# Kernel optimization log

Measured on AMD Instinct MI355X. Metric: run time of the kernel, lower is better.

The kernel has to match this reference:

```python
"""Two-layer bidirectional hybrid encoder trunk.

Layer 0 (even): pre-RMSNorm -> one combined input projection whose columns are split between
  A) order-2 Hyena gated long convolution (two-sided implicit filters, FFT convolution) and
  B) bidirectional multi-scale retention (RetNet chunkwise-recurrent form, one scan per direction);
  outputs concatenated -> one output projection -> residual; then pre-RMSNorm -> PEER expert retrieval -> residual.
Layer 1 (odd): pre-RMSNorm -> one combined input projection split between
  C) 2-D neighbourhood attention on the 64-wide token grid with a learned 2-D relative position bias and
  D) dilated sliding-window attention, three (window, dilation) branches merged by softmax-denominator weights;
  outputs concatenated -> one output projection -> residual; then pre-RMSNorm -> PEER -> residual.

Inputs: x (BATCH, SEQ, D_MODEL) float32 plus the learned parameters built in setup_inputs().
Output: (BATCH, SEQ, D_MODEL).
"""
import math
import jax
import jax.numpy as jnp
from jax import lax

D_MODEL = 1024
BATCH = 8
SEQ = 2048
DEPTH = 2

HEAD_DIM = 64
MIX_WIDTH = D_MODEL
GROUP_WIDTH = MIX_WIDTH // 2
EPS = 1e-6
NEG = -1e30
ROPE_THETA = 10000.0

HY_CHANNELS = GROUP_WIDTH
HY_ORDER = 2
HY_IN = (HY_ORDER + 1) * HY_CHANNELS
HY_SHORT = 3
HY_EMB = 33
HY_BANDS = (HY_EMB - 1) // 2
HY_FILTER_HIDDEN = 64
HY_FAST_DECAY = 0.3
HY_SLOW_DECAY = 1.5
HY_DECAY_TARGET = 1e-2
HY_MAX_DECAY = math.log(HY_DECAY_TARGET) / HY_FAST_DECAY
HY_MIN_DECAY = math.log(HY_DECAY_TARGET) / HY_SLOW_DECAY
HY_MOD_SHIFT = 0.05

RET_HEADS = GROUP_WIDTH // HEAD_DIM
RET_CHUNK = 128
EVEN_IN = HY_IN + 4 * GROUP_WIDTH

GRID_W = 64
NA_HEADS = GROUP_WIDTH // HEAD_DIM
NA_ROWS = 8
NA_COLS = 16

DIL_HEADS = GROUP_WIDTH // HEAD_DIM
DIL_BRANCHES = ((128, 1), (512, 4), (2048, 16))
ODD_IN = 3 * NA_HEADS * HEAD_DIM + 3 * DIL_HEADS * HEAD_DIM

PEER_HEADS = 8
PEER_KEYS = 128
PEER_EXPERTS = PEER_KEYS * PEER_KEYS
PEER_DK = 128
PEER_TOPK = 16
PEER_BLOCK = 128

N_EVEN = (DEPTH + 1) // 2
N_ODD = DEPTH // 2


F32 = jnp.float32


def _rms_norm(x, gain):
    xf = x.astype(F32)
    y = xf * lax.rsqrt(jnp.mean(xf * xf, axis=-1, keepdims=True) + EPS)
    return (y * gain.astype(F32)).astype(x.dtype)


def _head_rms(t, gain):
    t = t.astype(F32)
    return t * lax.rsqrt(jnp.mean(t * t, axis=-1, keepdims=True) + EPS) * gain.astype(F32)


def _rope(t):
    S, hd = t.shape[1], t.shape[-1]
    inv = ROPE_THETA ** (-jnp.arange(0, hd, 2, dtype=F32) / hd)
    ang = jnp.arange(S, dtype=F32)[:, None] * inv[None, :]
    cos = jnp.cos(ang)[None, :, None, :]
    sin = jnp.sin(ang)[None, :, None, :]
    t1, t2 = jnp.split(t.astype(F32), 2, axis=-1)
    return jnp.concatenate([t1 * cos - t2 * sin, t2 * cos + t1 * sin], axis=-1)


def _hyena_filters(L, fw1, fb1, fw2, fb2, fw3, fb3, fw_out, freq):
    '''Implicit two-sided filters for both orders; returns rfft of the circular (2L) filters, (L+1, ORDER, C).'''
    t_norm = jnp.linspace(0.0, 1.0, L, dtype=F32)[:, None]
    w = 2.0 * math.pi * jnp.arange(L, dtype=F32)[:, None] / L
    f = jnp.linspace(1e-4, HY_BANDS - 1, HY_BANDS, dtype=F32)[None, :]
    emb = jnp.concatenate([t_norm, jnp.cos(f * w), -jnp.sin(f * w)], axis=-1)
    fr = freq.astype(F32)
    hdn = jnp.sin(fr * (emb @ fw1.astype(F32) + fb1.astype(F32)))
    hdn = jnp.sin(fr * (hdn @ fw2.astype(F32) + fb2.astype(F32)))
    hdn = jnp.sin(fr * (hdn @ fw3.astype(F32) + fb3.astype(F32)))
    filt = (hdn @ fw_out.astype(F32)).reshape(L, HY_ORDER, 2, HY_CHANNELS)
    deltas = jnp.abs(jnp.linspace(HY_MIN_DECAY, HY_MAX_DECAY, HY_CHANNELS, dtype=F32))
    window = jnp.exp(-t_norm * deltas[None, :]) + HY_MOD_SHIFT
    filt = filt * window[:, None, None, :]
    fwd = filt[:, :, 0]
    bwd = filt[:, :, 1]
    circ = jnp.concatenate([fwd, jnp.zeros_like(fwd[:1]), bwd[:0:-1]], axis=0)
    return jnp.fft.rfft(circ, axis=0)


def _fft_long_conv(z, filt_f, skip):
    L = z.shape[1]
    zf = jnp.fft.rfft(z, n=2 * L, axis=1)
    y = jnp.fft.irfft(zf * filt_f[None], n=2 * L, axis=1)[:, :L]
    return y + z * skip.astype(F32)


def _hyena(u, conv_w, conv_b, fw1, fb1, fw2, fb2, fw3, fb3, fw_out, freq, skip):
    L = u.shape[1]
    up = jnp.pad(u, ((0, 0), (1, 1), (0, 0)))
    cw = conv_w.astype(F32)
    uc = up[:, :-2] * cw[0] + up[:, 1:-1] * cw[1] + up[:, 2:] * cw[2] + conv_b.astype(F32)
    v, x1, x2 = jnp.split(uc, 3, axis=-1)
    filt_f = _hyena_filters(L, fw1, fb1, fw2, fb2, fw3, fb3, fw_out, freq)
    z = x1 * _fft_long_conv(v, filt_f[:, 0], skip[0])
    return x2 * _fft_long_conv(z, filt_f[:, 1], skip[1])


def _retention_scan(q, k, v, log_g, strict):
    '''One-direction chunkwise retention: sum_{m<=n (or m<n)} gamma^(n-m) (q_n.k_m) v_m. q,k,v: (B,H,S,d).'''
    B, H, S, dk = q.shape
    dv = v.shape[-1]
    C = RET_CHUNK
    n = S // C
    qc = q.reshape(B, H, n, C, dk)
    kc = k.reshape(B, H, n, C, dk)
    vc = v.reshape(B, H, n, C, dv)
    pos = jnp.arange(C, dtype=F32)
    lg = log_g[:, None]
    diff = pos[:, None] - pos[None, :]
    keep = (diff > 0) if strict else (diff >= 0)
    dmat = jnp.where(keep[None], jnp.exp(lg[:, :, None] * jnp.maximum(diff, 0.0)[None]), 0.0)
    scores = jnp.einsum('bhncd,bhnkd->bhnck', qc, kc) * dmat[None, :, None]
    y_intra = jnp.einsum('bhnck,bhnke->bhnce', scores, vc)
    k_dec = jnp.exp(lg * (C - 1 - pos))
    q_dec = jnp.exp(lg * (pos + 1))
    kv = jnp.einsum('bhncd,bhnce->nbhde', kc * k_dec[None, :, None, :, None], vc)
    chunk_decay = jnp.exp(lg[:, 0] * C)[None, :, None, None]

    def step(state, kv_i):
        return state * chunk_decay + kv_i, state

    _, prev = lax.scan(step, jnp.zeros((B, H, dk, dv), F32), kv)
    y_cross = jnp.einsum('bhncd,nbhde->bhnce', qc * q_dec[None, :, None, :, None], prev)
    return (y_intra + y_cross).reshape(B, H, S, dv)


def _retention(r_in, log_decay_param, gn_gain):
    B, S, _ = r_in.shape
    rq, rk, rv, rg = jnp.split(r_in, 4, axis=-1)
    shp = (B, S, RET_HEADS, HEAD_DIM)
    q = _rope(rq.reshape(shp)).transpose(0, 2, 1, 3)
    k = (_rope(rk.reshape(shp)) * HEAD_DIM ** -0.5).transpose(0, 2, 1, 3)
    v = rv.reshape(shp).transpose(0, 2, 1, 3)
    log_g = -jnp.exp(log_decay_param.astype(F32))
    y_fwd = _retention_scan(q, k, v, log_g[0], False)
    rev = lambda t: t[:, :, ::-1]
    y_bwd = rev(_retention_scan(rev(q), rev(k), rev(v), log_g[1], True))
    y = (y_fwd + y_bwd).transpose(0, 2, 1, 3)
    y = y * lax.rsqrt(jnp.mean(y * y, axis=-1, keepdims=True) + EPS)
    y = y.reshape(B, S, GROUP_WIDTH) * gn_gain.astype(F32)
    return jax.nn.silu(rg) * y


def _neighbourhood_attention(q, k, v, rpb):
    B, S, H, hd = q.shape
    rows = S // GRID_W
    kh = min(NA_ROWS, rows)
    r = jnp.arange(rows)
    row_idx = jnp.clip(r - kh // 2, 0, rows - kh)[:, None] + jnp.arange(kh)[None, :]
    c = jnp.arange(GRID_W)
    c0 = jnp.clip(c - NA_COLS // 2, 0, GRID_W - NA_COLS)
    col_valid = (c[None, :] >= c0[:, None]) & (c[None, :] < c0[:, None] + NA_COLS)
    col_off = jnp.clip(c[None, :] - c[:, None] + NA_COLS - 1, 0, 2 * NA_COLS - 2)
    row_off = row_idx - r[:, None] + NA_ROWS - 1
    qg = q.reshape(B, rows, GRID_W, H, hd)
    kb = k.reshape(B, rows, GRID_W, H, hd)[:, row_idx]
    vb = v.reshape(B, rows, GRID_W, H, hd)[:, row_idx]
    s = jnp.einsum('brqhd,brkchd->bhrqkc', qg, kb)
    bias = rpb.astype(F32)[:, row_off[:, None, :, None], col_off[None, :, None, :]]
    s = jnp.where(col_valid[:, None, :], s + bias[None], NEG)
    p = jax.nn.softmax(s, axis=(-2, -1))
    o = jnp.einsum('bhrqkc,brkchd->brqhd', p, vb)
    return o.reshape(B, S, H, hd)


def _band_attention(q, k, v, radius):
    '''q,k,v: (N, L, hd); query i attends keys j with |i-j| <= radius. Returns out (N,L,hd), log-sum-exp (N,L).'''
    N, L, hd = q.shape
    blk = radius
    nb = -(-L // blk)
    pad = nb * blk - L
    qb = jnp.pad(q, ((0, 0), (0, pad), (0, 0))).reshape(N, nb, blk, hd)
    kp = jnp.pad(k, ((0, 0), (blk, blk + pad), (0, 0))).reshape(N, nb + 2, blk, hd)
    vp = jnp.pad(v, ((0, 0), (blk, blk + pad), (0, 0))).reshape(N, nb + 2, blk, hd)
    kb = jnp.concatenate([kp[:, :-2], kp[:, 1:-1], kp[:, 2:]], axis=2)
    vb = jnp.concatenate([vp[:, :-2], vp[:, 1:-1], vp[:, 2:]], axis=2)
    qi = (jnp.arange(nb)[:, None] * blk + jnp.arange(blk)[None, :])[:, :, None]
    kj = (jnp.arange(nb)[:, None] * blk - blk + jnp.arange(3 * blk)[None, :])[:, None, :]
    valid = (jnp.abs(kj - qi) <= radius) & (kj >= 0) & (kj < L)
    s = jnp.where(valid[None], jnp.einsum('nbqd,nbkd->nbqk', qb, kb), NEG)
    m = jnp.max(s, axis=-1, keepdims=True)
    p = jnp.exp(s - m)
    den = jnp.sum(p, axis=-1, keepdims=True)
    o = jnp.einsum('nbqk,nbkd->nbqd', p, vb) / den
    lse = (m + jnp.log(den))[..., 0]
    return o.reshape(N, nb * blk, hd)[:, :L], lse.reshape(N, nb * blk)[:, :L]


def _dilated_attention(q, k, v):
    B, S, H, hd = q.shape
    outs, lses = [], []
    for window, dil in DIL_BRANCHES:
        Ls = S // dil

        def to_sub(t, Ls=Ls, dil=dil):
            return t.reshape(B, Ls, dil, H, hd).transpose(0, 2, 3, 1, 4).reshape(B * dil * H, Ls, hd)

        o, lse = _band_attention(to_sub(q), to_sub(k), to_sub(v), window // (2 * dil))
        outs.append(o.reshape(B, dil, H, Ls, hd).transpose(0, 3, 1, 2, 4).reshape(B, S, H, hd))
        lses.append(lse.reshape(B, dil, H, Ls).transpose(0, 3, 1, 2).reshape(B, S, H))
    wts = jax.nn.softmax(jnp.stack(lses), axis=0)
    return jnp.sum(wts[..., None] * jnp.stack(outs), axis=0)


def _peer(xn, w_q, sub_keys, u, v):
    B, S, D = xn.shape
    T = B * S
    xt = xn.reshape(T, D)
    q = (xt @ w_q).astype(F32).reshape(T, PEER_HEADS, 2, PEER_DK // 2)
    sc = jnp.einsum('thpd,hpkd->thpk', q, sub_keys.astype(F32))
    s_top, i_top = lax.top_k(sc, PEER_TOPK)
    cand_s = (s_top[:, :, 0, :, None] + s_top[:, :, 1, None, :]).reshape(T, PEER_HEADS, PEER_TOPK * PEER_TOPK)
    cand_i = (i_top[:, :, 0, :, None] * PEER_KEYS + i_top[:, :, 1, None, :]).reshape(T, PEER_HEADS, PEER_TOPK * PEER_TOPK)
    g_s, pick = lax.top_k(cand_s, PEER_TOPK)
    experts = jnp.take_along_axis(cand_i, pick, axis=-1).reshape(T, PEER_HEADS * PEER_TOPK)
    gates = jax.nn.softmax(g_s, axis=-1).reshape(T, PEER_HEADS * PEER_TOPK)
    nblk = T // PEER_BLOCK

    def block(args):
        xb, eb, gb = args
        ub = jnp.take(u, eb, axis=0)
        act = jax.nn.gelu(jnp.einsum('td,tkd->tk', xb, ub).astype(F32)) * gb
        vb = jnp.take(v, eb, axis=0)
        return jnp.einsum('tk,tkd->td', act, vb.astype(F32))

    out = lax.map(block, (xt.reshape(nblk, PEER_BLOCK, D),
                          experts.reshape(nblk, PEER_BLOCK, -1),
                          gates.reshape(nblk, PEER_BLOCK, -1)))
    return out.reshape(B, S, D)


def setup_inputs(seed: int = 0) -> dict:
    key = jax.random.key(seed)
    ks = iter(jax.random.split(key, 32))

    def nrm(shape, std):
        return std * jax.random.normal(next(ks), shape, F32)

    Hf = HY_FILTER_HIDDEN
    ret_init = jnp.log(-jnp.log1p(-jnp.power(2.0, -5.0 - jnp.arange(RET_HEADS, dtype=F32))))
    return {
        'x': nrm((BATCH, SEQ, D_MODEL), 1.0),
        'mix_norm_gain': 1.0 + nrm((DEPTH, D_MODEL), 0.02),
        'ffn_norm_gain': 1.0 + nrm((DEPTH, D_MODEL), 0.02),
        'ev_w_in': nrm((N_EVEN, D_MODEL, EVEN_IN), D_MODEL ** -0.5),
        'ev_w_out': nrm((N_EVEN, MIX_WIDTH, D_MODEL), MIX_WIDTH ** -0.5),
        'hy_conv_w': nrm((N_EVEN, HY_SHORT, HY_IN), HY_SHORT ** -0.5),
        'hy_conv_b': nrm((N_EVEN, HY_IN), 0.02),
        'hy_fw1': nrm((N_EVEN, HY_EMB, Hf), HY_EMB ** -0.5),
        'hy_fb1': nrm((N_EVEN, Hf), 0.1),
        'hy_fw2': nrm((N_EVEN, Hf, Hf), Hf ** -0.5),
        'hy_fb2': nrm((N_EVEN, Hf), 0.1),
        'hy_fw3': nrm((N_EVEN, Hf, Hf), Hf ** -0.5),
        'hy_fb3': nrm((N_EVEN, Hf), 0.1),
        'hy_fw_out': nrm((N_EVEN, Hf, HY_ORDER * 2 * HY_CHANNELS), 0.01),
        'hy_freq': 1.0 + nrm((N_EVEN, Hf), 0.05),
        'hy_skip': nrm((N_EVEN, HY_ORDER, HY_CHANNELS), 1.0),
        'ret_log_decay': ret_init[None, None, :] + nrm((N_EVEN, 2, RET_HEADS), 0.05),
        'ret_gn_gain': 1.0 + nrm((N_EVEN, GROUP_WIDTH), 0.02),
        'od_w_in': nrm((N_ODD, D_MODEL, ODD_IN), D_MODEL ** -0.5),
        'od_w_out': nrm((N_ODD, MIX_WIDTH, D_MODEL), MIX_WIDTH ** -0.5),
        'na_qk_gain': 1.0 + nrm((N_ODD, 2, HEAD_DIM), 0.02),
        'na_rpb': nrm((N_ODD, NA_HEADS, 2 * NA_ROWS - 1, 2 * NA_COLS - 1), 0.05),
        'dil_qk_gain': 1.0 + nrm((N_ODD, 2, HEAD_DIM), 0.02),
        'peer_w_q': nrm((DEPTH, D_MODEL, PEER_HEADS * PEER_DK), D_MODEL ** -0.5),
        'peer_sub_keys': nrm((DEPTH, PEER_HEADS, 2, PEER_KEYS, PEER_DK // 2), (PEER_DK // 2) ** -0.5),
        'peer_u': nrm((DEPTH, PEER_EXPERTS, D_MODEL), D_MODEL ** -0.5),
        'peer_v': nrm((DEPTH, PEER_EXPERTS, D_MODEL), PEER_HEADS ** -0.5),
    }


def reference(x, mix_norm_gain, ffn_norm_gain, ev_w_in, ev_w_out, hy_conv_w, hy_conv_b,
              hy_fw1, hy_fb1, hy_fw2, hy_fb2, hy_fw3, hy_fb3, hy_fw_out, hy_freq, hy_skip,
              ret_log_decay, ret_gn_gain, od_w_in, od_w_out, na_qk_gain, na_rpb, dil_qk_gain,
              peer_w_q, peer_sub_keys, peer_u, peer_v):
    B, S, _ = x.shape
    scale = HEAD_DIM ** -0.5
    for layer in range(DEPTH):
        h = _rms_norm(x, mix_norm_gain[layer])
        if layer % 2 == 0:
            e = layer // 2
            proj = (h @ ev_w_in[e]).astype(F32)
            a_out = _hyena(proj[..., :HY_IN], hy_conv_w[e], hy_conv_b[e], hy_fw1[e], hy_fb1[e],
                           hy_fw2[e], hy_fb2[e], hy_fw3[e], hy_fb3[e], hy_fw_out[e], hy_freq[e], hy_skip[e])
            b_out = _retention(proj[..., HY_IN:], ret_log_decay[e], ret_gn_gain[e])
            mixed = jnp.concatenate([a_out, b_out], axis=-1).astype(x.dtype) @ ev_w_out[e]
        else:
            o = layer // 2
            proj = (h @ od_w_in[o]).astype(F32)
            na_q, na_k, na_v, dl_q, dl_k, dl_v = jnp.split(proj, 6, axis=-1)
            shp = (B, S, NA_HEADS, HEAD_DIM)
            nq = _head_rms(na_q.reshape(shp), na_qk_gain[o, 0]) * scale
            nk = _head_rms(na_k.reshape(shp), na_qk_gain[o, 1])
            c_out = _neighbourhood_attention(nq, nk, na_v.reshape(shp), na_rpb[o])
            dshp = (B, S, DIL_HEADS, HEAD_DIM)
            dq = _rope(_head_rms(dl_q.reshape(dshp), dil_qk_gain[o, 0])) * scale
            dk = _rope(_head_rms(dl_k.reshape(dshp), dil_qk_gain[o, 1]))
            d_out = _dilated_attention(dq, dk, dl_v.reshape(dshp))
            mixed = jnp.concatenate([c_out.reshape(B, S, -1), d_out.reshape(B, S, -1)],
                                    axis=-1).astype(x.dtype) @ od_w_out[o]
        x = x + mixed.astype(x.dtype)
        x = x + _peer(_rms_norm(x, ffn_norm_gain[layer]), peer_w_q[layer], peer_sub_keys[layer],
                      peer_u[layer], peer_v[layer]).astype(x.dtype)
    return x
```

## Files before the change

kernel.hip:

```cpp
#include <hip/hip_runtime.h>
#include <cstdio>
#include <math.h>
#include <stdint.h>

__device__ __forceinline__ int ltid() { int t = threadIdx.x; asm volatile("" : "+v"(t)); return t; }
namespace pg8 {
#define PG8_LAS __attribute__((address_space(3)))
typedef unsigned short bf16_t;
typedef short bf16x8 __attribute__((ext_vector_type(8)));
typedef float f32x4 __attribute__((ext_vector_type(4)));
typedef unsigned u32x4 __attribute__((ext_vector_type(4)));
constexpr int BM = 256, BK = 64, HALF = 128, HTB = HALF * BK * 2  , STAGE_BYTES = 8 * HTB, NXCD = 8, WGM = 4;

__host__ __device__ __forceinline__ int lds_byte(int r, int c) { const int st = (r >> 4) * 2 + (c >> 5), rr = r & 15, cc = c & 31, ob = rr * 64 + cc * 2; return st * 1024 + (ob ^ (((ob >> 9) & 1) << 5)); }
__host__ __device__ __forceinline__ void stage_rc(int b, int& R, int& C) { const int st = b / 1024, sb = b % 1024, swz = sb ^ (((sb >> 9) & 1) << 5); R = (st >> 1) * 16 + swz / 64; C = (st & 1) * 32 + (swz % 64) / 2; }
__host__ __device__ __forceinline__ int perm32(int rho) { const int n = rho >> 4, i = rho & 15; return 8 * (i >> 2) + 4 * n + (i & 3); }

struct Unit { int pm, pn; };
struct Gemm { const bf16_t* A; const bf16_t* Bt; int M, N, K; };

struct StaticOrder {
    int nM, nN, nwg, G, c;
    __host__ __device__ __forceinline__ void init(int M, int N, int G_, int c_) { nM = M / BM; nN = N / BM; nwg = nM * nN; G = G_; c = c_; }
    __host__ __device__ __forceinline__ bool next(int i, Unit& u) const {
        const long L = (long)i * G + c; if (L >= nwg) return false;
        int wgid = (int)L; { const int q = nwg / NXCD, r = nwg % NXCD, xcd = wgid % NXCD, off = wgid / NXCD; wgid = (xcd < r ? xcd * (q + 1) : r * (q + 1) + (xcd - r) * q) + off; }
        const int nig = WGM * nN, gid = wgid / nig, fm = gid * WGM, gsz = (nM - fm) < WGM ? (nM - fm) : WGM;
        u.pm = fm + ((wgid % nig) % gsz); u.pn = (wgid % nig) / gsz; return true;
    }
    __device__ __forceinline__ void a_ready(const Unit&) const {}
    __device__ __forceinline__ void done(const Unit&) const {}
};

__device__ __forceinline__ unsigned cvt_pk_bf16(float lo, float hi) { unsigned r; asm volatile("v_cvt_pk_bf16_f32 %0, %1, %2" : "=v"(r) : "v"(lo), "v"(hi)); return r; }
typedef float f32x2 __attribute__((ext_vector_type(2)));
__device__ __forceinline__ f32x2 gelu_pk(f32x2 v) {
    const f32x2 av = __builtin_elementwise_abs(v), d = av * 0.2316418882f + 1.0f;
    f32x2 t; t.x = __builtin_amdgcn_rcpf(d.x); t.y = __builtin_amdgcn_rcpf(d.y);
    f32x2 q = t * 0.5307027145f + (-0.7265760135f); q = q * t + 0.7107068705f; q = q * t + (-0.142248368f); q = q * t + 0.127414796f; q = q * t;
    const f32x2 s = (v * v) * (-0.72134752044f);
    f32x2 e; e.x = __builtin_amdgcn_exp2f(s.x); e.y = __builtin_amdgcn_exp2f(s.y);
    const f32x2 m = v * (q * e), r = v - m;
    f32x2 o; o.x = v.x < 0.f ? m.x : r.x; o.y = v.y < 0.f ? m.y : r.y; return o;
}

template <int ACT  > struct EpiBf16 {
    static constexpr bool PERM = true, AFTER_DRAIN = false, HEADMAP = false, F8_RECOMP = false; static_assert(ACT == 0 || ACT == 1, "EpiBf16: ACT is 0 (none) or 1 (gelu_pk)");
    bf16_t* O; int ldc; const float* bias; int split_cols; size_t split_stride; float scale0;
    __device__ __forceinline__ void operator()(const f32x4 (&acc)[2][2][4][2], const Unit& u, int wr, int wc, int fr, int fq) const {
        const int row0 = u.pm * BM + wr * 64 + fr; int colt = u.pn * BM; bf16_t* base = O;
        float sc = 1.f; if (split_cols) { const int t = colt / split_cols; base += (size_t)t * split_stride; colt -= t * split_cols; if (t == 0) sc = scale0; }
        const int col0 = colt + wc * 32 + 8 * fq, bcol0 = u.pn * BM + wc * 32 + 8 * fq;
        f32x4 bv[2][2];
#pragma unroll
        for (int bj = 0; bj < 2; ++bj)
#pragma unroll
            for (int n = 0; n < 2; ++n) bv[bj][n] = bias ? *(const f32x4*)(bias + bcol0 + bj * HALF + 4 * n) : (f32x4){0.f, 0.f, 0.f, 0.f};
#pragma unroll
        for (int ai = 0; ai < 2; ++ai)
#pragma unroll
            for (int m = 0; m < 4; ++m) { bf16_t* rowp = base + (size_t)(row0 + ai * HALF + m * 16) * ldc + col0;
#pragma unroll
                for (int bj = 0; bj < 2; ++bj) { f32x4 v0 = acc[ai][bj][m][0] + bv[bj][0], v1 = acc[ai][bj][m][1] + bv[bj][1];
                    if (ACT == 1) { f32x2 a = gelu_pk((f32x2){v0[0], v0[1]}), b = gelu_pk((f32x2){v0[2], v0[3]}), c = gelu_pk((f32x2){v1[0], v1[1]}), d = gelu_pk((f32x2){v1[2], v1[3]});
                        v0 = (f32x4){a.x, a.y, b.x, b.y}; v1 = (f32x4){c.x, c.y, d.x, d.y}; }
                    v0 = v0 * sc; v1 = v1 * sc; u32x4 w; w.x = cvt_pk_bf16(v0[0], v0[1]); w.y = cvt_pk_bf16(v0[2], v0[3]); w.z = cvt_pk_bf16(v1[0], v1[1]); w.w = cvt_pk_bf16(v1[2], v1[3]);
                    *(u32x4*)(rowp + bj * HALF) = w; } }
    }
};

template <bool RBF>
struct EpiResXB {
    static constexpr bool PERM = false, AFTER_DRAIN = false, HEADMAP = false, F8_RECOMP = true;
    const void* R; int ldc; bf16_t* XB; float* rowss; float oscale  ;
    __device__ __forceinline__ void operator()(const f32x4 (&acc)[2][2][4][2], const Unit& u, int wr, int wc, int fr, int fq) const {
        typedef __bf16 bf2v __attribute__((ext_vector_type(2))); typedef float f2v __attribute__((ext_vector_type(2))); typedef unsigned u2v __attribute__((ext_vector_type(2)));
        const int row0 = u.pm * BM + wr * 64 + fr, col0 = u.pn * BM + wc * 32 + 4 * fq;
#pragma unroll
        for (int ai = 0; ai < 2; ++ai)
#pragma unroll
            for (int m = 0; m < 4; ++m) { const int row = row0 + ai * HALF + m * 16; const size_t off = (size_t)row * ldc + col0; float ss = 0.f;
#pragma unroll
                for (int bj = 0; bj < 2; ++bj)
#pragma unroll
                    for (int n = 0; n < 2; ++n) { f32x4 rv;
                        if (RBF) { const u2v rw = *(const u2v*)((const bf16_t*)R + off + bj * HALF + n * 16);
                            rv[0] = __builtin_bit_cast(float, rw.x << 16); rv[1] = __builtin_bit_cast(float, rw.x & 0xffff0000u); rv[2] = __builtin_bit_cast(float, rw.y << 16); rv[3] = __builtin_bit_cast(float, rw.y & 0xffff0000u); }
                        else rv = *(const f32x4*)((const float*)R + off + bj * HALF + n * 16);
                        const f32x4 v = acc[ai][bj][m][n] * oscale + rv;
                        ss += (v[0] * v[0] + v[1] * v[1]) + (v[2] * v[2] + v[3] * v[3]);
                        f2v lo; lo.x = v[0]; lo.y = v[1]; f2v hi; hi.x = v[2]; hi.y = v[3]; u2v w; w.x = __builtin_bit_cast(unsigned, __builtin_convertvector(lo, bf2v)); w.y = __builtin_bit_cast(unsigned, __builtin_convertvector(hi, bf2v));
                        *(u2v*)(XB + off + bj * HALF + n * 16) = w; }
                ss += __shfl_xor(ss, 16); ss += __shfl_xor(ss, 32);
                if (fq == 0) rowss[(size_t)row * 16 + u.pn * 4 + wc] = ss; }
    }
};
struct EpiBf16Row {
    static constexpr bool PERM = true, AFTER_DRAIN = false, HEADMAP = false, F8_RECOMP = false;
    bf16_t* O; int ldc; const float* rowss; float invk, eps;
    __device__ __forceinline__ void operator()(const f32x4 (&acc)[2][2][4][2], const Unit& u, int wr, int wc, int fr, int fq) const {
        const int row0 = u.pm * BM + wr * 64 + fr; const int col0 = u.pn * BM + wc * 32 + 8 * fq;
#pragma unroll
        for (int ai = 0; ai < 2; ++ai)
#pragma unroll
            for (int m = 0; m < 4; ++m) { const int row = row0 + ai * HALF + m * 16; const f32x4* rp = (const f32x4*)(rowss + (size_t)row * 16); const f32x4 p0 = rp[0], p1 = rp[1], p2 = rp[2], p3 = rp[3];
                const float rs = (((p0[0] + p0[1]) + (p0[2] + p0[3])) + ((p1[0] + p1[1]) + (p1[2] + p1[3]))) + (((p2[0] + p2[1]) + (p2[2] + p2[3])) + ((p3[0] + p3[1]) + (p3[2] + p3[3])));
                const float sc = 1.0f / sqrtf(rs * invk + eps); bf16_t* rowp = O + (size_t)row * ldc + col0;
#pragma unroll
                for (int bj = 0; bj < 2; ++bj) { const f32x4 v0 = acc[ai][bj][m][0] * sc, v1 = acc[ai][bj][m][1] * sc;
                    u32x4 w; w.x = cvt_pk_bf16(v0[0], v0[1]); w.y = cvt_pk_bf16(v0[2], v0[3]); w.z = cvt_pk_bf16(v1[0], v1[1]); w.w = cvt_pk_bf16(v1[2], v1[3]);
                    *(u32x4*)(rowp + bj * HALF) = w; } }
    }
};
template <int MODE> struct EpiHead {
    static constexpr bool PERM = true, AFTER_DRAIN = false, HEADMAP = true, F8_RECOMP = false;
    bf16_t* O; int ldc; const float* na_gain; const float* dil_gain; const float* CS  ; int posmask; float eps; float oscale  ;
    __device__ __forceinline__ void operator()(const f32x4 (&acc)[2][2][4][2], const Unit& u, int wr, int wc, int fr, int fq) const {
        const int which = u.pn >> 1;
        bool do_norm, do_rope; float sc; const float* gain = na_gain;
        if (MODE == 0) { do_norm = false; do_rope = which < 2; sc = (which == 1) ? 0.125f : 1.0f; }
        else { do_norm = (which != 2 && which != 5); do_rope = (which == 3 || which == 4); sc = (which == 0 || which == 3) ? 0.125f : 1.0f;
               gain = (which < 2) ? na_gain + which * 64 : dil_gain + (which == 4 ? 64 : 0); }
        const int row0 = u.pm * BM + wr * 64 + fr, col0 = u.pn * BM + wc * 64 + 8 * fq;
        f32x4 gv[2][2];
#pragma unroll
        for (int bj = 0; bj < 2; ++bj)
#pragma unroll
            for (int n = 0; n < 2; ++n) { gv[bj][n] = (f32x4){sc, sc, sc, sc}; if (MODE == 1 && do_norm) gv[bj][n] = *(const f32x4*)(gain + 32 * bj + 8 * fq + 4 * n) * sc; }
#pragma unroll
        for (int ai = 0; ai < 2; ++ai)
#pragma unroll
            for (int m = 0; m < 4; ++m) { const int row = row0 + ai * HALF + m * 16;
                f32x4 v[2][2];
#pragma unroll
                for (int bj = 0; bj < 2; ++bj)
#pragma unroll
                    for (int n = 0; n < 2; ++n) v[bj][n] = acc[ai][bj][m][n] * oscale;
                float r = 1.0f;
                if (MODE == 1 && do_norm) { float ss = 0.f;
#pragma unroll
                    for (int bj = 0; bj < 2; ++bj)
#pragma unroll
                        for (int n = 0; n < 2; ++n) ss += (v[bj][n][0] * v[bj][n][0] + v[bj][n][1] * v[bj][n][1]) + (v[bj][n][2] * v[bj][n][2] + v[bj][n][3] * v[bj][n][3]);
                    ss += __shfl_xor(ss, 16); ss += __shfl_xor(ss, 32); r = 1.0f / sqrtf(ss * (1.0f / 64.0f) + eps); }
#pragma unroll
                for (int bj = 0; bj < 2; ++bj)
#pragma unroll
                    for (int n = 0; n < 2; ++n) v[bj][n] = v[bj][n] * gv[bj][n] * r;
                if (do_rope) { const f32x4* cp = (const f32x4*)(CS + ((size_t)(row & posmask) * 32 + 8 * fq) * 2);
#pragma unroll
                    for (int n = 0; n < 2; ++n) { const f32x4 c01 = cp[2 * n], c23 = cp[2 * n + 1]; const f32x4 a = v[0][n], b = v[1][n];
                        v[0][n][0] = a[0] * c01[0] - b[0] * c01[1]; v[1][n][0] = b[0] * c01[0] + a[0] * c01[1];
                        v[0][n][1] = a[1] * c01[2] - b[1] * c01[3]; v[1][n][1] = b[1] * c01[2] + a[1] * c01[3];
                        v[0][n][2] = a[2] * c23[0] - b[2] * c23[1]; v[1][n][2] = b[2] * c23[0] + a[2] * c23[1];
                        v[0][n][3] = a[3] * c23[2] - b[3] * c23[3]; v[1][n][3] = b[3] * c23[2] + a[3] * c23[3]; } }
                bf16_t* rowp = O + (size_t)row * ldc + col0;
#pragma unroll
                for (int bj = 0; bj < 2; ++bj) { u32x4 w; w.x = cvt_pk_bf16(v[bj][0][0], v[bj][0][1]); w.y = cvt_pk_bf16(v[bj][0][2], v[bj][0][3]); w.z = cvt_pk_bf16(v[bj][1][0], v[bj][1][1]); w.w = cvt_pk_bf16(v[bj][1][2], v[bj][1][3]);
                    *(u32x4*)(rowp + 32 * bj) = w; } }
    }
};
struct EpiF32R {
    static constexpr bool PERM = false, AFTER_DRAIN = false, HEADMAP = false, F8_RECOMP = false;
    float* C; int ldc; const float* R;
    __device__ __forceinline__ void operator()(const f32x4 (&acc)[2][2][4][2], const Unit& u, int wr, int wc, int fr, int fq) const {
        const int row0 = u.pm * BM + wr * 64 + fr, col0 = u.pn * BM + wc * 32 + 4 * fq;
#pragma unroll
        for (int ai = 0; ai < 2; ++ai)
#pragma unroll
            for (int m = 0; m < 4; ++m) { const size_t off = (size_t)(row0 + ai * HALF + m * 16) * ldc + col0;
#pragma unroll
                for (int bj = 0; bj < 2; ++bj)
#pragma unroll
                    for (int n = 0; n < 2; ++n) { f32x4 v = acc[ai][bj][m][n]; if (R) v = v + *(const f32x4*)(R + off + bj * HALF + n * 16); *(f32x4*)(C + off + bj * HALF + n * 16) = v; } }
    }
};

template <class Epi, class Sched, bool ALIGN_EPI = false, bool SP2 = false, bool F8 = false>
__device__ __forceinline__ void gemm_phase(PG8_LAS unsigned char* lds, const Gemm g, const Sched& S, const Epi& E) {
    const int tid = ltid(), wid = __builtin_amdgcn_readfirstlane(tid >> 6), lane = tid & 63, wr = wid >> 2, wc = wid & 3, fr = lane & 15, fq = lane >> 4;
    const int K = g.K, rowb = F8 ? K : 2 * K, nt = rowb / (BK * 2);
    unsigned voffA[2], voffB[2];
#pragma unroll
    for (int i = 0; i < 2; ++i) { int R, C; stage_rc(tid * 16 + i * 8192, R, C); const int Rb = Epi::HEADMAP ? (64 * (R >> 5) + perm32(R & 31)) : (Epi::PERM ? ((R & ~31) + perm32(R & 31)) : R);
        voffA[i] = (unsigned)(R * rowb + 2 * C); voffB[i] = (unsigned)(Rb * rowb + 2 * C); }
    auto voffA_of = [&](int t_, int i_) -> unsigned { asm volatile("" : "+v"(t_)); int R, C; stage_rc(t_ * 16 + i_ * 8192, R, C); return (unsigned)(R * rowb + 2 * C); };
    auto voffB_of = [&](int t_, int i_) -> unsigned { asm volatile("" : "+v"(t_)); int R, C; stage_rc(t_ * 16 + i_ * 8192, R, C); const int Rb = Epi::HEADMAP ? (64 * (R >> 5) + perm32(R & 31)) : (Epi::PERM ? ((R & ~31) + perm32(R & 31)) : R); return (unsigned)(Rb * rowb + 2 * C); };
    (void)voffA_of; (void)voffB_of;
    const size_t kstep = (size_t)(BK * 2);
    const size_t hstep = (size_t)HALF * rowb;
    const size_t tstep = 2 * hstep;
    const size_t bstep = Epi::HEADMAP ? (size_t)32 * rowb : hstep;
    const unsigned ldsw = (unsigned)wid * 1024u;
    const int aoff = F8 ? lds_byte(wr * 64 + fr, fq * 16) : lds_byte(wr * 64 + fr, fq * 8), boff = F8 ? lds_byte(wc * 32 + fr, fq * 16) : lds_byte(wc * 32 + fr, fq * 8);
    constexpr int akst = F8 ? 16 : 1024, bkst = F8 ? 16 : 1024;
#define PG8_SA(b, h) (((b) * 2 + (h)) * HTB)
#define PG8_SB(b, h) ((4 + (b) * 2 + (h)) * HTB)
#define PG8_STAGE(bufoff, gbase, voff) do { _Pragma("unroll") for (int _i = 0; _i < 2; ++_i) \
        { unsigned vo_ = (voff)[_i]; if constexpr (F8 && Epi::F8_RECOMP) vo_ = voff##_of(tid, _i); else if constexpr (F8) asm volatile("" : "+v"(vo_));        \
        __builtin_amdgcn_global_load_lds((const unsigned*)((const char*)(gbase) + vo_), (PG8_LAS unsigned*)(lds + (bufoff) + ldsw + _i * 8192), 16, 0, 0); } } while (0)
#define PG8_LDA(dst, b, h) do { _Pragma("unroll") for (int m = 0; m < 4; ++m) { if constexpr (F8) { const PG8_LAS unsigned char* p_ = lds + PG8_SA(b, h) + aoff + m * 2048; \
        dst##8[m] = *(const PG8_LAS v8i_*)p_; } \
        else { _Pragma("unroll") for (int k = 0; k < 2; ++k) dst[m][k] = *(const PG8_LAS bf16x8*)(lds + PG8_SA(b, h) + aoff + m * 2048 + k * akst); } } } while (0)
#define PG8_LDB(dst, b, h) do { _Pragma("unroll") for (int n = 0; n < 2; ++n) { if constexpr (F8) { const PG8_LAS unsigned char* p_ = lds + PG8_SB(b, h) + boff + n * 2048; \
        dst##8[n] = *(const PG8_LAS v8i_*)p_; } \
        else { _Pragma("unroll") for (int k = 0; k < 2; ++k) dst[n][k] = *(const PG8_LAS bf16x8*)(lds + PG8_SB(b, h) + boff + n * 2048 + k * bkst); } } } while (0)
#define PG8_MMA(ai, bj, At, Bt) do { __builtin_amdgcn_s_setprio(1); _Pragma("unroll") for (int m = 0; m < 4; ++m) _Pragma("unroll") for (int n = 0; n < 2; ++n) { \
        if constexpr (F8) acc[ai][bj][m][n] = __builtin_amdgcn_mfma_scale_f32_16x16x128_f8f6f4(Bt##8[n], At##8[m], acc[ai][bj][m][n], 0, 0, 0, 0, 0, 0); \
        else { _Pragma("unroll") for (int k = 0; k < 2; ++k) acc[ai][bj][m][n] = __builtin_amdgcn_mfma_f32_16x16x32_bf16(Bt[n][k], At[m][k], acc[ai][bj][m][n], 0, 0, 0); } } \
        __builtin_amdgcn_s_setprio(0); } while (0)
#define PG8_WAIT_V(n) asm volatile("s_waitcnt vmcnt(" #n ")" ::: "memory")
#define PG8_WAIT_L(n) asm volatile("s_waitcnt lgkmcnt(" #n ")" ::: "memory")
#define PG8_BAR __builtin_amdgcn_s_barrier()
#define PG8_SCHED __builtin_amdgcn_sched_barrier(0)
    Unit cur, nxt; int ui = 0;
    if (!S.next(0, cur)) return;
    f32x4 acc[2][2][4][2];
#pragma unroll
    for (int a = 0; a < 2; ++a)
#pragma unroll
        for (int b = 0; b < 2; ++b)
#pragma unroll
            for (int m = 0; m < 4; ++m)
#pragma unroll
                for (int n = 0; n < 2; ++n) acc[a][b][m][n] = (f32x4){0.f, 0.f, 0.f, 0.f};
    bf16x8 At[4][2], B0[2][2], B1[2][2];
    typedef int v4i_ __attribute__((ext_vector_type(4))); typedef int v8i_ __attribute__((ext_vector_type(8)));
    v8i_ At8[4], B08[2], B18[2];
    (void)At; (void)B0; (void)B1; (void)At8; (void)B08; (void)B18;
    const char* cA = (const char*)g.A + (size_t)cur.pm * tstep; const char* cB = (const char*)g.Bt + (size_t)cur.pn * tstep;
    S.a_ready(cur);
    if constexpr (SP2) {
        PG8_STAGE(PG8_SB(0, 0), cB, voffB); PG8_STAGE(PG8_SB(0, 1), cB + bstep, voffB); PG8_STAGE(PG8_SA(0, 0), cA, voffA); PG8_STAGE(PG8_SA(0, 1), cA + hstep, voffA);
        if (wr == 1) PG8_BAR;
        PG8_WAIT_V(2); PG8_BAR;
        PG8_STAGE(PG8_SB(1, 0), cB + kstep, voffB); PG8_STAGE(PG8_SA(1, 0), cA + kstep, voffA); PG8_STAGE(PG8_SB(1, 1), cB + bstep + kstep, voffB);
        PG8_WAIT_V(6); PG8_BAR;
    } else {
        PG8_STAGE(PG8_SB(0, 0), cB, voffB); PG8_STAGE(PG8_SA(0, 0), cA, voffA); PG8_STAGE(PG8_SB(0, 1), cB + bstep, voffB); PG8_STAGE(PG8_SA(0, 1), cA + hstep, voffA);
        if (wr == 1) PG8_BAR;
        PG8_WAIT_V(4); PG8_BAR;
        PG8_STAGE(PG8_SB(1, 0), cB + kstep, voffB); PG8_STAGE(PG8_SA(1, 0), cA + kstep, voffA); PG8_STAGE(PG8_SB(1, 1), cB + bstep + kstep, voffB);
        PG8_WAIT_V(6); PG8_BAR;
    }
    for (;;) {
        const bool has_next = S.next(ui + 1, nxt);
        const char* nA = has_next ? (const char*)g.A + (size_t)nxt.pm * tstep : cA; const char* nB = has_next ? (const char*)g.Bt + (size_t)nxt.pn * tstep : cB;
#pragma unroll 1
        for (int t = 0; t < nt; t += 2) {
            const bool last = (t == nt - 2);
            const char* a1 = cA + (size_t)(t + 1) * kstep;
            const char* a2 = last ? nA : cA + (size_t)(t + 2) * kstep; const char* b2 = last ? nB : cB + (size_t)(t + 2) * kstep;
            const char* a3 = a2 + kstep; const char* b3 = b2 + kstep;
            if (last && has_next) S.a_ready(nxt);
            if constexpr (SP2) {
            PG8_LDB(B0, 0, 0); PG8_LDB(B1, 0, 1); PG8_SCHED; PG8_LDA(At, 0, 0); PG8_STAGE(PG8_SA(1, 1), a1 + hstep, voffA);
            PG8_WAIT_V(8); PG8_WAIT_L(0); PG8_BAR; PG8_MMA(0, 0, At, B0); PG8_MMA(0, 1, At, B1); PG8_BAR; PG8_SCHED;
            PG8_LDA(At, 0, 1); PG8_STAGE(PG8_SB(0, 0), b2, voffB); PG8_STAGE(PG8_SB(0, 1), b2 + bstep, voffB); PG8_STAGE(PG8_SA(0, 0), a2, voffA);
            PG8_WAIT_V(8); PG8_WAIT_L(0); PG8_BAR; PG8_MMA(1, 0, At, B0); PG8_MMA(1, 1, At, B1); PG8_BAR; PG8_SCHED;
            PG8_LDB(B0, 1, 0); PG8_LDB(B1, 1, 1); PG8_SCHED; PG8_LDA(At, 1, 0); PG8_STAGE(PG8_SA(0, 1), a2 + hstep, voffA);
            PG8_WAIT_V(8); PG8_WAIT_L(0); PG8_BAR; PG8_MMA(0, 0, At, B0); PG8_MMA(0, 1, At, B1); PG8_BAR; PG8_SCHED;
            PG8_LDA(At, 1, 1); PG8_STAGE(PG8_SB(1, 0), b3, voffB); PG8_STAGE(PG8_SB(1, 1), b3 + bstep, voffB); PG8_STAGE(PG8_SA(1, 0), a3, voffA);
            PG8_WAIT_V(8); PG8_WAIT_L(0); PG8_BAR; PG8_MMA(1, 0, At, B0); PG8_MMA(1, 1, At, B1); PG8_BAR; PG8_SCHED;
            } else {
            PG8_LDB(B0, 0, 0); PG8_SCHED; PG8_LDA(At, 0, 0); PG8_STAGE(PG8_SA(1, 1), a1 + hstep, voffA);
            PG8_WAIT_L(8); PG8_BAR; PG8_WAIT_L(0); PG8_MMA(0, 0, At, B0); PG8_BAR; PG8_SCHED;
            PG8_LDB(B1, 0, 1); PG8_STAGE(PG8_SB(0, 0), b2, voffB);
            PG8_BAR; PG8_WAIT_L(0); PG8_MMA(0, 1, At, B1); PG8_BAR;
            PG8_LDA(At, 0, 1); PG8_STAGE(PG8_SA(0, 0), a2, voffA);
            PG8_BAR; PG8_WAIT_L(0); PG8_MMA(1, 0, At, B0); PG8_BAR; PG8_SCHED;
            PG8_STAGE(PG8_SB(0, 1), b2 + bstep, voffB);
            PG8_WAIT_V(6); PG8_BAR; PG8_MMA(1, 1, At, B1); PG8_BAR;
            PG8_LDB(B0, 1, 0); PG8_SCHED; PG8_LDA(At, 1, 0); PG8_STAGE(PG8_SA(0, 1), a2 + hstep, voffA);
            PG8_WAIT_L(8); PG8_BAR; PG8_WAIT_L(0); PG8_MMA(0, 0, At, B0); PG8_BAR; PG8_SCHED;
            PG8_LDB(B1, 1, 1); PG8_STAGE(PG8_SB(1, 0), b3, voffB);
            PG8_BAR; PG8_WAIT_L(0); PG8_MMA(0, 1, At, B1); PG8_BAR;
            PG8_LDA(At, 1, 1); PG8_STAGE(PG8_SA(1, 0), a3, voffA);
            PG8_BAR; PG8_WAIT_L(0); PG8_MMA(1, 0, At, B0); PG8_BAR; PG8_SCHED;
            PG8_STAGE(PG8_SB(1, 1), b3 + bstep, voffB);
            PG8_WAIT_V(6); PG8_BAR; PG8_MMA(1, 1, At, B1); PG8_BAR;
            }
        }
        if constexpr (ALIGN_EPI) { if (wr == 0) PG8_BAR; }
        if constexpr (!Epi::AFTER_DRAIN) { const int l2_ = ltid() & 63; E(acc, cur, wr, wc, l2_ & 15, l2_ >> 4); S.done(cur); }
        if (!has_next) break;
#pragma unroll
        for (int a = 0; a < 2; ++a)
#pragma unroll
            for (int b = 0; b < 2; ++b)
#pragma unroll
                for (int m = 0; m < 4; ++m)
#pragma unroll
                    for (int n = 0; n < 2; ++n) acc[a][b][m][n] = (f32x4){0.f, 0.f, 0.f, 0.f};
        cur = nxt; cA = nA; cB = nB; ++ui;
        if constexpr (ALIGN_EPI) { if (wr == 1) PG8_BAR; }
    }
    PG8_WAIT_V(0);
    if constexpr (!ALIGN_EPI) { if (wr == 0) PG8_BAR; }
    PG8_BAR;
    if constexpr (Epi::AFTER_DRAIN) { E.fused(acc, cur, wr, wc, fr, fq, lds, wid, lane); S.done(cur); }
#undef PG8_SA
#undef PG8_SB
#undef PG8_STAGE
#undef PG8_LDA
#undef PG8_LDB
#undef PG8_MMA
#undef PG8_WAIT_V
#undef PG8_WAIT_L
#undef PG8_BAR
#undef PG8_SCHED
}
}

namespace {
constexpr int NB = 8, S = 2048, D = 1024, T = NB * S;
constexpr int EVEN_IN = 3584, ODD_IN = 3072, HY_IN = 1536, HYC = 512;
constexpr float EPS = 1e-6f;
#define LAS __attribute__((address_space(3)))
typedef unsigned short bf16;
typedef unsigned v4u __attribute__((ext_vector_type(4)));
constexpr int LDS_BYTES = 147456;
__device__ __forceinline__ unsigned f2bf(float f) { unsigned u = __builtin_bit_cast(unsigned, f); return (u + 0x7fffu + ((u >> 16) & 1u)) >> 16; }
__device__ __forceinline__ unsigned pk2(float lo, float hi) { return f2bf(lo) | (f2bf(hi) << 16); }
typedef __bf16 bf2_t_ __attribute__((ext_vector_type(2)));
typedef float f32x2_t_ __attribute__((ext_vector_type(2)));
__device__ __forceinline__ unsigned pkbf(float lo, float hi) { f32x2_t_ v; v.x = lo; v.y = hi; return __builtin_bit_cast(unsigned, __builtin_convertvector(v, bf2_t_)); }
__device__ __forceinline__ float bf2f(unsigned short b) { return __builtin_bit_cast(float, (unsigned)b << 16); }
__device__ __forceinline__ float bflo(unsigned w) { return __builtin_bit_cast(float, w << 16); }
__device__ __forceinline__ float bfhi(unsigned w) { return __builtin_bit_cast(float, w & 0xffff0000u); }
__device__ __forceinline__ float4 ld4bf(const unsigned short* p) { const uint2 w = *(const uint2*)p; return make_float4(bflo(w.x), bfhi(w.x), bflo(w.y), bfhi(w.y)); }

constexpr float W8_SCALE = 32.0f;
__device__ __forceinline__ unsigned pk4_fp8(float a, float b, float c, float d) { int w = 0; w = __builtin_amdgcn_cvt_pk_fp8_f32(a, b, w, false); w = __builtin_amdgcn_cvt_pk_fp8_f32(c, d, w, true); return (unsigned)w; }
__device__ __forceinline__ float wave_sum(float v) {
#pragma unroll
    for (int o = 1; o < 64; o <<= 1) v += __shfl_xor(v, o);
    return v;
}

__device__ __forceinline__ void k_rmsnorm(int vb, int tid, const float* x, const float* __restrict__ gain, float* y, unsigned short* yb) {
    const int row = vb * 4 + (tid >> 6), lane = tid & 63;
    const float4* xr = (const float4*)(x + (size_t)row * D);
    const float4* g4 = (const float4*)gain;
    float4 v[4]; float s = 0.f;
#pragma unroll
    for (int j = 0; j < 4; ++j) { v[j] = xr[lane + 64 * j]; s += v[j].x * v[j].x + v[j].y * v[j].y + v[j].z * v[j].z + v[j].w * v[j].w; }
    s = wave_sum(s);
    const float r = 1.0f / sqrtf(s * (1.0f / D) + EPS);
#pragma unroll
    for (int j = 0; j < 4; ++j) { const float4 g = g4[lane + 64 * j]; float4 o; o.x = v[j].x * r * g.x; o.y = v[j].y * r * g.y; o.z = v[j].z * r * g.z; o.w = v[j].w * r * g.w;
        if (y) ((float4*)(y + (size_t)row * D))[lane + 64 * j] = o;
        if (yb) { uint2 w; w.x = pk2(o.x, o.y); w.y = pk2(o.z, o.w); ((uint2*)(yb + (size_t)row * D))[lane + 64 * j] = w; } }
}


typedef short bf16x8 __attribute__((ext_vector_type(8)));
typedef float f32x16 __attribute__((ext_vector_type(16)));
typedef unsigned u32x4 __attribute__((ext_vector_type(4)));
typedef unsigned u32x2 __attribute__((ext_vector_type(2)));
typedef __bf16 bf16x2_t __attribute__((ext_vector_type(2)));
typedef float f32x2_t __attribute__((ext_vector_type(2)));
__device__ __forceinline__ float max3f(float a, float b, float c) { return fmaxf(fmaxf(a, b), c); }
__device__ __forceinline__ int f2sort(float f) { const int b = __float_as_int(f); return b ^ ((b >> 31) & 0x7fffffff); }
__device__ __forceinline__ float sort2f(int k) { return __int_as_float(k ^ ((k >> 31) & 0x7fffffff)); }
__device__ __forceinline__ void ce_desc(int& a, int& b) { const int hi = a > b ? a : b, lo = a > b ? b : a; a = hi; b = lo; }
template <int N> __device__ __forceinline__ void bitonic_sort_desc(int (&a)[N]) {
#pragma unroll
    for (int k = 2; k <= N; k <<= 1)
#pragma unroll
        for (int j = k >> 1; j >= 1; j >>= 1)
#pragma unroll
            for (int i = 0; i < N; ++i) { const int l = i ^ j; if (l > i) { if ((i & k) == 0) ce_desc(a[i], a[l]); else ce_desc(a[l], a[i]); } }
}
__device__ __forceinline__ void top16_merge(int (&a)[16], const int (&b)[16]) {
#pragma unroll
    for (int i = 0; i < 16; ++i) a[i] = a[i] > b[15 - i] ? a[i] : b[15 - i];
#pragma unroll
    for (int j = 8; j >= 1; j >>= 1)
#pragma unroll
        for (int i = 0; i < 16; ++i) { const int l = i ^ j; if (l > i) ce_desc(a[i], a[l]); }
}
template <bool QLDS>
__device__ __forceinline__ void peer_select_unit(const unsigned short* Qb, const unsigned short* SKB, int tt, int h, int lane, LAS float* scr, unsigned short* EXPo, float* GATEo) {
    const int r32 = lane & 31, hh = lane >> 5;
    const int t = tt * 32 + r32;
    bf16x8 qpre[2][4];
    if (QLDS) {
#pragma unroll
        for (int p = 0; p < 2; ++p)
#pragma unroll
            for (int ks = 0; ks < 4; ++ks) qpre[p][ks] = *(const LAS bf16x8*)((const LAS unsigned char*)scr + r32 * 256 + (((p * 8 + ks * 2 + hh) ^ (r32 & 15)) * 16));
    }
#pragma unroll 1
    for (int p = 0; p < 2; ++p) {
        f32x16 acc[4];
#pragma unroll
        for (int kt = 0; kt < 4; ++kt)
#pragma unroll
            for (int i = 0; i < 16; ++i) acc[kt][i] = 0.f;
        bf16x8 qf[4];
#pragma unroll
        for (int ks = 0; ks < 4; ++ks) { if (QLDS) qf[ks] = p ? qpre[1][ks] : qpre[0][ks]; else qf[ks] = *(const bf16x8*)(Qb + (size_t)t * D + h * 128 + p * 64 + ks * 16 + hh * 8); }
#pragma unroll
        for (int kt = 0; kt < 4; ++kt)
#pragma unroll
            for (int ks = 0; ks < 4; ++ks) {
                const bf16x8 kf = *(const bf16x8*)(SKB + ((size_t)((h * 2 + p) * 128 + kt * 32 + r32)) * 64 + ks * 16 + hh * 8);
                acc[kt] = __builtin_amdgcn_mfma_f32_32x32x16_bf16(kf, qf[ks], acc[kt], 0, 0, 0);
            }
        int g[4][16];
#pragma unroll
        for (int kt = 0; kt < 4; ++kt)
#pragma unroll
            for (int i = 0; i < 16; ++i) {
                const unsigned key = (unsigned)(kt * 32 + (i & 3) + 8 * (i >> 2)) + 4u * (unsigned)hh;
                const float av = acc[kt][i];
                g[kt][i] = f2sort(__uint_as_float((__float_as_uint(av) & ~127u) | key));
            }
#pragma unroll
        for (int kt = 0; kt < 4; ++kt) bitonic_sort_desc(g[kt]);
        top16_merge(g[0], g[1]); top16_merge(g[2], g[3]); top16_merge(g[0], g[2]);
        int pb[16];
#pragma unroll
        for (int i = 0; i < 16; ++i) pb[i] = __shfl_xor(g[0][i], 32);
        top16_merge(g[0], pb);
#pragma unroll
        for (int i = 0; i < 16; ++i) scr[(p * 16 + i) * 64 + lane] = sort2f(g[0][i]);
    }
    float ta[16], tb[16];
#pragma unroll
    for (int i = 0; i < 16; ++i) { ta[i] = scr[i * 64 + lane]; tb[i] = scr[(16 + i) * 64 + lane]; }
    int cand[32];
#pragma unroll
    for (int i = 25; i < 32; ++i) cand[i] = (int)0x80000000;
    {
        int c = 0;
#pragma unroll
        for (int a = 0; a < 16; ++a)
#pragma unroll
            for (int bq = 0; bq < 16; ++bq) {
                if ((a + 1) * (bq + 1) <= 16) {
                    const float sum = ta[a] + tb[bq];
                    const int packed = f2sort(__uint_as_float((__float_as_uint(sum) & ~255u) | (unsigned)(a * 16 + bq)));
                    if ((c & 1) == 0) cand[c >> 1] = packed;
                    else cand[c >> 1] = hh ? packed : cand[c >> 1];
                    ++c;
                }
            }
    }
    bitonic_sort_desc(cand);
    int top[16], pb2[16];
#pragma unroll
    for (int i = 0; i < 16; ++i) { top[i] = cand[i]; pb2[i] = __shfl_xor(cand[i], 32); }
    top16_merge(top, pb2);
    if (hh == 0) {
        float gs[16]; unsigned es[16];
#pragma unroll
        for (int i = 0; i < 16; ++i) {
            const float gv = sort2f(top[i]); const unsigned bits = __float_as_uint(gv);
            const unsigned ka = __float_as_uint(scr[((bits >> 4) & 15u) * 64 + lane]) & 127u, kb = __float_as_uint(scr[(16 + (bits & 15u)) * 64 + lane]) & 127u;
            gs[i] = gv; es[i] = ka * 128u + kb;
        }
        float sm = 0.f; const float g0 = gs[0];
#pragma unroll
        for (int i = 0; i < 16; ++i) { gs[i] = __expf(gs[i] - g0); sm += gs[i]; }
        const float inv = 1.0f / sm;
        u32x4* eo = (u32x4*)(EXPo + (size_t)t * 128 + h * 16);
        u32x4 w0, w1;
        w0.x = es[0] | (es[1] << 16); w0.y = es[2] | (es[3] << 16); w0.z = es[4] | (es[5] << 16); w0.w = es[6] | (es[7] << 16);
        w1.x = es[8] | (es[9] << 16); w1.y = es[10] | (es[11] << 16); w1.z = es[12] | (es[13] << 16); w1.w = es[14] | (es[15] << 16);
        eo[0] = w0; eo[1] = w1;
        float4* go = (float4*)(GATEo + (size_t)t * 128 + h * 16);
#pragma unroll
        for (int i = 0; i < 4; ++i) go[i] = make_float4(gs[4 * i] * inv, gs[4 * i + 1] * inv, gs[4 * i + 2] * inv, gs[4 * i + 3] * inv);
    }
}

struct EpiQSel {
    static constexpr bool PERM = true, AFTER_DRAIN = true, HEADMAP = false, F8_RECOMP = true;
    const float* rowss; float invk, eps; const unsigned short* SKB; unsigned short* EXPo; float* GATEo;
    __device__ __forceinline__ void operator()(const pg8::f32x4 (&)[2][2][4][2], const pg8::Unit&, int, int, int, int) const {}
    __device__ __forceinline__ void fused(const pg8::f32x4 (&acc)[2][2][4][2], const pg8::Unit& u, int wr, int wc, int fr, int fq, PG8_LAS unsigned char* lds, int wid, int lane) const {
#pragma unroll
        for (int ai = 0; ai < 2; ++ai)
#pragma unroll
            for (int m = 0; m < 4; ++m) { const int row = ai * 128 + wr * 64 + m * 16 + fr; const pg8::f32x4* rp = (const pg8::f32x4*)(rowss + (size_t)(u.pm * 256 + row) * 16); const pg8::f32x4 p0 = rp[0], p1 = rp[1], p2 = rp[2], p3 = rp[3];
                const float rs = (((p0[0] + p0[1]) + (p0[2] + p0[3])) + ((p1[0] + p1[1]) + (p1[2] + p1[3]))) + (((p2[0] + p2[1]) + (p2[2] + p2[3])) + ((p3[0] + p3[1]) + (p3[2] + p3[3])));
                const float sc = 1.0f / sqrtf(rs * invk + eps); const int rr = row & 31;
#pragma unroll
                for (int bj = 0; bj < 2; ++bj) { const pg8::f32x4 v0 = acc[ai][bj][m][0] * sc, v1 = acc[ai][bj][m][1] * sc;
                    pg8::u32x4 w; w.x = pg8::cvt_pk_bf16(v0[0], v0[1]); w.y = pg8::cvt_pk_bf16(v0[2], v0[3]); w.z = pg8::cvt_pk_bf16(v1[0], v1[1]); w.w = pg8::cvt_pk_bf16(v1[2], v1[3]);
                    *(PG8_LAS pg8::u32x4*)(lds + (bj * 8 + (row >> 5)) * 8192 + rr * 256 + (((4 * wc + fq) ^ (rr & 15)) * 16)) = w; } }
        __syncthreads();
#pragma unroll 1
        for (int hs = 0; hs < 2; ++hs) peer_select_unit<true>(nullptr, SKB, u.pm * 8 + wid, 2 * u.pn + hs, lane, (LAS float*)(lds + (hs * 8 + wid) * 8192), EXPo, GATEo);
        __syncthreads();
    }
};
struct OneUnit {
    pg8::Unit u0;
    __device__ __forceinline__ bool next(int k, pg8::Unit& u) const { if (k != 0) return false; u = u0; return true; }
    __device__ __forceinline__ void a_ready(const pg8::Unit&) const {}
    __device__ __forceinline__ void done(const pg8::Unit&) const {}
};

constexpr float U8_SCALE = 45.0f, V8_SCALE = 4.0f;
__device__ __forceinline__ float dot2bf(unsigned a, bf16x2_t b, float c) { return __builtin_amdgcn_fdot2_f32_bf16(__builtin_bit_cast(bf16x2_t, a), b, c, false); }
__device__ __forceinline__ unsigned pk8_fp4(float4 a, float4 b, float sc) {
    unsigned w = 0u;
    w = __builtin_amdgcn_cvt_scalef32_pk_fp4_f32(w, a.x * sc, a.y * sc, 1.0f, 0); w = __builtin_amdgcn_cvt_scalef32_pk_fp4_f32(w, a.z * sc, a.w * sc, 1.0f, 1);
    w = __builtin_amdgcn_cvt_scalef32_pk_fp4_f32(w, b.x * sc, b.y * sc, 1.0f, 2); w = __builtin_amdgcn_cvt_scalef32_pk_fp4_f32(w, b.z * sc, b.w * sc, 1.0f, 3);
    return w; }
__device__ __forceinline__ void peer_gather_token(const unsigned short* XNb, const float* rowss, const unsigned char* U8, const unsigned char* V8, const unsigned short* EXPi, const float* GATEi, float* XS, const float* ngain, unsigned short* Hn, int t, int lane, LAS float* scr) {
    asm volatile("" : "+v"(lane));
    const int eg = lane >> 3, seg = lane & 7;
    LAS float* wact = scr;
    const unsigned idw = ((const unsigned*)(EXPi + (size_t)t * 128))[lane];
    const float gt_e = GATEi[(size_t)t * 128 + 2 * lane], gt_o = GATEi[(size_t)t * 128 + 2 * lane + 1];
    float rs_;
    { const float4* rp = (const float4*)(rowss + (size_t)t * 16); const float4 p0 = rp[0], p1 = rp[1], p2 = rp[2], p3 = rp[3];
      rs_ = (((p0.x + p0.y) + (p0.z + p0.w)) + ((p1.x + p1.y) + (p1.z + p1.w))) + (((p2.x + p2.y) + (p2.z + p2.w)) + ((p3.x + p3.y) + (p3.z + p3.w))); }
    const float xsc = (1.0f / sqrtf(rs_ * (1.0f / D) + EPS)) * (1.0f / U8_SCALE);
    u32x4 xr[4][4];
#pragma unroll
    for (int i = 0; i < 4; ++i) { const unsigned short* xp = XNb + (size_t)t * D + (i * 8 + seg) * 32;
#pragma unroll
        for (int q = 0; q < 4; ++q) xr[i][q] = *(const u32x4*)(xp + 8 * q); }
    auto gid = [&](int g) -> unsigned { const unsigned w = (unsigned)__shfl((int)idw, g * 4 + (eg >> 1)); return (eg & 1) ? (w >> 16) : (w & 0xffffu); };
    auto load_u = [&](unsigned e, u32x4 (&uu)[4]) { const unsigned char* ur = U8 + (size_t)e * (D / 2) + seg * 16;
#pragma unroll
        for (int i = 0; i < 4; ++i) uu[i] = *(const u32x4*)(ur + i * 128); };
    auto dot_u = [&](int g, unsigned e, const u32x4 (&uu)[4]) {
        float s0 = 0.f, s1 = 0.f;
#pragma unroll
        for (int i = 0; i < 4; ++i) {
            const unsigned w[4] = {uu[i].x, uu[i].y, uu[i].z, uu[i].w};
#pragma unroll
            for (int k = 0; k < 4; ++k) {
                const unsigned xw[4] = {xr[i][k].x, xr[i][k].y, xr[i][k].z, xr[i][k].w};
                s0 = dot2bf(xw[0], __builtin_amdgcn_cvt_scalef32_pk_bf16_fp4(w[k], 1.0f, 0), s0);
                s1 = dot2bf(xw[1], __builtin_amdgcn_cvt_scalef32_pk_bf16_fp4(w[k], 1.0f, 1), s1);
                s0 = dot2bf(xw[2], __builtin_amdgcn_cvt_scalef32_pk_bf16_fp4(w[k], 1.0f, 2), s0);
                s1 = dot2bf(xw[3], __builtin_amdgcn_cvt_scalef32_pk_bf16_fp4(w[k], 1.0f, 3), s1);
            }
        }
        float s = (s0 + s1) * xsc;
        s += __shfl_xor(s, 1); s += __shfl_xor(s, 2); s += __shfl_xor(s, 4);
        const float gate_e = __shfl(gt_e, g * 4 + (eg >> 1)), gate_o = __shfl(gt_o, g * 4 + (eg >> 1));
        const float gate = (eg & 1) ? gate_o : gate_e;
        const float ge = 0.5f * s * (1.0f + tanhf(0.7978845608028654f * (s + 0.044715f * s * s * s)));
        if (seg == 0) wact[g * 8 + eg] = ge * gate * (1.0f / V8_SCALE); };
    LAS unsigned short* ids16 = (LAS unsigned short*)(scr + 128);
    ((LAS unsigned*)(scr + 128))[lane] = idw;
    float acc[16];
#pragma unroll
    for (int i = 0; i < 16; ++i) acc[i] = 0.f;
    auto load_v = [&](int g, u32x2 (&vv)[8]) {
#pragma unroll
        for (int j = 0; j < 8; ++j) { const unsigned e = ids16[g * 8 + j]; vv[j] = *(const u32x2*)(V8 + (size_t)e * (D / 2) + lane * 8); } };
    auto fma_v = [&](int g, const u32x2 (&vv)[8]) {
#pragma unroll
        for (int j = 0; j < 8; ++j) {
            __builtin_amdgcn_sched_barrier(0);
            const float a = wact[g * 8 + j];
            const unsigned w[2] = {vv[j].x, vv[j].y};
#pragma unroll
            for (int k = 0; k < 2; ++k) {
                const f32x2_t e0 = __builtin_amdgcn_cvt_scalef32_pk_f32_fp4(w[k], 1.0f, 0), e1 = __builtin_amdgcn_cvt_scalef32_pk_f32_fp4(w[k], 1.0f, 1);
                const f32x2_t e2 = __builtin_amdgcn_cvt_scalef32_pk_f32_fp4(w[k], 1.0f, 2), e3 = __builtin_amdgcn_cvt_scalef32_pk_f32_fp4(w[k], 1.0f, 3);
                acc[8 * k + 0] = fmaf(a, e0.x, acc[8 * k + 0]); acc[8 * k + 1] = fmaf(a, e0.y, acc[8 * k + 1]); acc[8 * k + 2] = fmaf(a, e1.x, acc[8 * k + 2]); acc[8 * k + 3] = fmaf(a, e1.y, acc[8 * k + 3]);
                acc[8 * k + 4] = fmaf(a, e2.x, acc[8 * k + 4]); acc[8 * k + 5] = fmaf(a, e2.y, acc[8 * k + 5]); acc[8 * k + 6] = fmaf(a, e3.x, acc[8 * k + 6]); acc[8 * k + 7] = fmaf(a, e3.y, acc[8 * k + 7]);
            }
        } };
    {
        u32x4 uA[4], uB[4]; u32x2 vA[8], vB[8]; unsigned eA = gid(0), eB;
        load_u(eA, uA);
#pragma unroll 1
        for (int g = 0; g < 16; g += 2) {
            eB = gid(g + 1); load_u(eB, uB);
            load_v(g, vA);
            dot_u(g, eA, uA);
            if (g > 0) fma_v(g - 1, vB);
            if (g + 2 < 16) { eA = gid(g + 2); load_u(eA, uA); }
            load_v(g + 1, vB);
            dot_u(g + 1, eB, uB);
            fma_v(g, vA);
        }
        fma_v(15, vB);
    }
    float ss = 0.f;
    { const u32x4* bp = (const u32x4*)(XNb + (size_t)t * D + lane * 16); const u32x4 b0 = bp[0], b1 = bp[1];
      const unsigned bw[8] = {b0.x, b0.y, b0.z, b0.w, b1.x, b1.y, b1.z, b1.w};
#pragma unroll
      for (int q = 0; q < 8; ++q) { acc[2 * q] += bflo(bw[q]); acc[2 * q + 1] += bfhi(bw[q]); } }
#pragma unroll
    for (int q = 0; q < 16; ++q) ss = fmaf(acc[q], acc[q], ss);
    if (!Hn) {
        float4* o = (float4*)(XS + (size_t)t * D + lane * 16);
#pragma unroll
        for (int q = 0; q < 4; ++q) o[q] = make_float4(acc[4 * q], acc[4 * q + 1], acc[4 * q + 2], acc[4 * q + 3]);
    } else {
        u32x4 x0, x1;
        x0.x = pkbf(acc[0], acc[1]); x0.y = pkbf(acc[2], acc[3]); x0.z = pkbf(acc[4], acc[5]); x0.w = pkbf(acc[6], acc[7]);
        x1.x = pkbf(acc[8], acc[9]); x1.y = pkbf(acc[10], acc[11]); x1.z = pkbf(acc[12], acc[13]); x1.w = pkbf(acc[14], acc[15]);
        u32x4* xo = (u32x4*)(const_cast<unsigned short*>(XNb) + (size_t)t * D + lane * 16); xo[0] = x0; xo[1] = x1;
    }
    if (Hn) {
        ss = wave_sum(ss);
        const float rn = 1.0f / sqrtf(ss * (1.0f / D) + EPS);
        const float4* g4 = (const float4*)(ngain + lane * 16);
        const float4 ga = g4[0], gb = g4[1], gc = g4[2], gd = g4[3];
        u32x4 w0;
        w0.x = pk4_fp8(acc[0] * rn * ga.x, acc[1] * rn * ga.y, acc[2] * rn * ga.z, acc[3] * rn * ga.w); w0.y = pk4_fp8(acc[4] * rn * gb.x, acc[5] * rn * gb.y, acc[6] * rn * gb.z, acc[7] * rn * gb.w);
        w0.z = pk4_fp8(acc[8] * rn * gc.x, acc[9] * rn * gc.y, acc[10] * rn * gc.z, acc[11] * rn * gc.w); w0.w = pk4_fp8(acc[12] * rn * gd.x, acc[13] * rn * gd.y, acc[14] * rn * gd.z, acc[15] * rn * gd.w);
        *(u32x4*)((unsigned char*)Hn + (size_t)t * D + lane * 16) = w0;
    }
}


template <int MODE>
__device__ __forceinline__ void head_prep_task(int task, unsigned short* base, const float* na_gain, const float* dil_gain, const float2* CS) {
    const int h = task & 7, t = (task >> 3) & (T - 1), which = __builtin_amdgcn_readfirstlane(task >> 17);
    unsigned short* p;
    bool do_rope, do_scale; const float* gain = nullptr;
    if (MODE == 0) { p = base + (size_t)t * 2048 + which * 512 + h * 64; do_rope = true; do_scale = (which == 1); }
    else { const int colbase = (which == 0 ? 0 : which == 1 ? 512 : which == 2 ? 1536 : 2048); p = base + (size_t)t * ODD_IN + colbase + h * 64;
           do_rope = which >= 2; do_scale = (which == 0 || which == 2); gain = (which < 2) ? na_gain + which * 64 : dil_gain + (which - 2) * 64; }
    u32x4 w[8];
#pragma unroll
    for (int i = 0; i < 8; ++i) w[i] = ((const u32x4*)p)[i];
    float v[64];
#pragma unroll
    for (int i = 0; i < 8; ++i) { v[8 * i] = bflo(w[i].x); v[8 * i + 1] = bfhi(w[i].x); v[8 * i + 2] = bflo(w[i].y); v[8 * i + 3] = bfhi(w[i].y);
        v[8 * i + 4] = bflo(w[i].z); v[8 * i + 5] = bfhi(w[i].z); v[8 * i + 6] = bflo(w[i].w); v[8 * i + 7] = bfhi(w[i].w); }
    if (MODE == 1) {
        float ss = 0.f;
#pragma unroll
        for (int i = 0; i < 64; ++i) ss = fmaf(v[i], v[i], ss);
        const float r = 1.0f / sqrtf(ss * (1.0f / 64.0f) + EPS);
#pragma unroll
        for (int i = 0; i < 64; ++i) v[i] = v[i] * r * gain[i];
    }
    if (do_rope) {
        const float4* cp = (const float4*)(CS + (size_t)(t & (S - 1)) * 32);
#pragma unroll
        for (int i = 0; i < 16; ++i) { const float4 c2 = cp[i];
            const float a0 = v[2 * i], b0 = v[2 * i + 32], a1 = v[2 * i + 1], b1 = v[2 * i + 33];
            v[2 * i] = a0 * c2.x - b0 * c2.y; v[2 * i + 32] = b0 * c2.x + a0 * c2.y;
            v[2 * i + 1] = a1 * c2.z - b1 * c2.w; v[2 * i + 33] = b1 * c2.z + a1 * c2.w; }
    }
    const float sc = do_scale ? 0.125f : 1.0f;
#pragma unroll
    for (int i = 0; i < 8; ++i) { u32x4 o; o.x = pkbf(v[8 * i] * sc, v[8 * i + 1] * sc); o.y = pkbf(v[8 * i + 2] * sc, v[8 * i + 3] * sc); o.z = pkbf(v[8 * i + 4] * sc, v[8 * i + 5] * sc); o.w = pkbf(v[8 * i + 6] * sc, v[8 * i + 7] * sc);
        ((u32x4*)p)[i] = o; }
}


__device__ __forceinline__ void hy_filters_item(int item, float* smem  , const float* fw1, const float* fb1, const float* fw2, const float* fb2, const float* fw3, const float* fb3,
                                                const float* fw_out, const float* freq, unsigned short* GFf, unsigned short* GFb) {
    const int tid = ltid(), l0 = item * 8;
    float* emb = smem; float* h1 = smem + 8 * 40; float* h2 = h1 + 512; float* h3 = h2 + 512;
    if (tid < 8 * 33) {
        const int pp = tid / 33, k = tid % 33, l = l0 + pp;
        float e;
        if (k == 0) e = (float)l / (float)(S - 1);
        else {
            const int j = (k - 1) & 15;
            const float f = 1e-4f + (float)j * ((15.0f - 1e-4f) / 15.0f);
            const float w = 6.283185307179586f * (float)l / (float)S;
            const float a = f * w;
            e = (k <= 16) ? cosf(a) : -sinf(a);
        }
        emb[pp * 40 + k] = e;
    }
    __syncthreads();
    const int pp = tid >> 6, j = tid & 63;
    { float s = fb1[j];
#pragma unroll 11
      for (int i = 0; i < 33; ++i) s += emb[pp * 40 + i] * fw1[i * 64 + j];
      h1[pp * 64 + j] = sinf(freq[j] * s); }
    __syncthreads();
    { float s = fb2[j];
#pragma unroll 16
      for (int i = 0; i < 64; ++i) s += h1[pp * 64 + i] * fw2[i * 64 + j];
      h2[pp * 64 + j] = sinf(freq[j] * s); }
    __syncthreads();
    { float s = fb3[j];
#pragma unroll 16
      for (int i = 0; i < 64; ++i) s += h2[pp * 64 + i] * fw3[i * 64 + j];
      h3[pp * 64 + j] = sinf(freq[j] * s); }
    __syncthreads();
    const float MAXD = logf(1e-2f) / 0.3f, MIND = logf(1e-2f) / 1.5f;
#pragma unroll 1
    for (int col = tid; col < 2048; col += 512) {
        float acc[8];
#pragma unroll
        for (int q = 0; q < 8; ++q) acc[q] = 0.f;
#pragma unroll 1
        for (int i0 = 0; i0 < 64; i0 += 32) {
            float wv[32];
#pragma unroll
            for (int i = 0; i < 32; ++i) wv[i] = fw_out[(i0 + i) * 2048 + col];
#pragma unroll
            for (int i = 0; i < 32; ++i)
#pragma unroll
                for (int q = 0; q < 8; ++q) acc[q] = fmaf(h3[q * 64 + i0 + i], wv[i], acc[q]);
        }
        const int o = col >> 10, d = (col >> 9) & 1, c = col & 511;
        const float delta = fabsf(MIND + (float)c * ((MAXD - MIND) / 511.0f));
#pragma unroll
        for (int q = 0; q < 8; ++q) { const float tn = (float)(l0 + q) / (float)(S - 1); acc[q] *= expf(-tn * delta) + 0.05f; }
        v4u w; w.x = pk2(acc[0], acc[1]); w.y = pk2(acc[2], acc[3]); w.z = pk2(acc[4], acc[5]); w.w = pk2(acc[6], acc[7]);
        unsigned short* dst = (d ? GFb : GFf) + ((size_t)o * HYC + c) * S + l0;
        *(v4u*)dst = w;
    }
    __syncthreads();
}

constexpr int P0_NFW = 3;
__device__ __forceinline__ void hy_filters_wave(int item, int cw, int lane, LAS float* scr, const float* fw1, const float* fb1, const float* fw2, const float* fb2, const float* fw3, const float* fb3,
                                                const float* fw_out, const float* freq, unsigned short* GFf, unsigned short* GFb) {
    asm volatile("" : "+v"(lane));
    const int l0 = item * 8;
    LAS float* emb = scr; LAS float* h1 = scr + 320; LAS float* h2 = h1 + 512; LAS float* h3 = h2 + 512;
    if (lane < 33) {
#pragma unroll
        for (int pp = 0; pp < 8; ++pp) { const int l = l0 + pp; float e;
            if (lane == 0) e = (float)l / (float)(S - 1);
            else { const int j = (lane - 1) & 15; const float f = 1e-4f + (float)j * ((15.0f - 1e-4f) / 15.0f); const float w = 6.283185307179586f * (float)l / (float)S; const float a = f * w;
                   e = (lane <= 16) ? cosf(a) : -sinf(a); }
            emb[pp * 40 + lane] = e; }
    }
    __builtin_amdgcn_wave_barrier();
    const float fq = freq[lane];
    { float wv[33];
#pragma unroll
      for (int i = 0; i < 33; ++i) wv[i] = fw1[i * 64 + lane];
      const float bb = fb1[lane];
#pragma unroll 1
      for (int pp = 0; pp < 8; ++pp) { float s = bb;
#pragma unroll
          for (int i = 0; i < 33; ++i) s = fmaf(emb[pp * 40 + i], wv[i], s);
          h1[pp * 64 + lane] = sinf(fq * s); } }
    __builtin_amdgcn_wave_barrier();
    { float wv[64];
#pragma unroll
      for (int i = 0; i < 64; ++i) wv[i] = fw2[i * 64 + lane];
      const float bb = fb2[lane];
#pragma unroll 1
      for (int pp = 0; pp < 8; ++pp) { float s = bb;
#pragma unroll
          for (int i = 0; i < 64; ++i) s = fmaf(h1[pp * 64 + i], wv[i], s);
          h2[pp * 64 + lane] = sinf(fq * s); } }
    __builtin_amdgcn_wave_barrier();
    { float wv[64];
#pragma unroll
      for (int i = 0; i < 64; ++i) wv[i] = fw3[i * 64 + lane];
      const float bb = fb3[lane];
#pragma unroll 1
      for (int pp = 0; pp < 8; ++pp) { float s = bb;
#pragma unroll
          for (int i = 0; i < 64; ++i) s = fmaf(h2[pp * 64 + i], wv[i], s);
          h3[pp * 64 + lane] = sinf(fq * s); } }
    __builtin_amdgcn_wave_barrier();
    const float MAXD = logf(1e-2f) / 0.3f, MIND = logf(1e-2f) / 1.5f;
#pragma unroll 1
    for (int col = cw * 64 + lane; col < 2048; col += P0_NFW * 64) {
        float acc[8];
#pragma unroll
        for (int q = 0; q < 8; ++q) acc[q] = 0.f;
#pragma unroll 1
        for (int i0 = 0; i0 < 64; i0 += 32) {
            float wv[32];
#pragma unroll
            for (int i = 0; i < 32; ++i) wv[i] = fw_out[(i0 + i) * 2048 + col];
#pragma unroll
            for (int i = 0; i < 32; ++i)
#pragma unroll
                for (int q = 0; q < 8; ++q) acc[q] = fmaf(h3[q * 64 + i0 + i], wv[i], acc[q]);
        }
        const int o = col >> 10, d = (col >> 9) & 1, c = col & 511;
        const float delta = fabsf(MIND + (float)c * ((MAXD - MIND) / 511.0f));
#pragma unroll
        for (int q = 0; q < 8; ++q) { const float tn = (float)(l0 + q) / (float)(S - 1); acc[q] *= expf(-tn * delta) + 0.05f; }
        v4u w; w.x = pk2(acc[0], acc[1]); w.y = pk2(acc[2], acc[3]); w.z = pk2(acc[4], acc[5]); w.w = pk2(acc[6], acc[7]);
        unsigned short* dst = (d ? GFb : GFf) + ((size_t)o * HYC + c) * S + l0;
        *(v4u*)dst = w;
    }
}

constexpr int HY_ROWV = 2056;
constexpr int HY_VZ_BYTES = 16 * HY_ROWV * 2;
constexpr int HY_GSTRIDE = 8224;
constexpr int HY_GCH = 4 * HY_GSTRIDE;
constexpr int HY_GC_OFF = HY_VZ_BYTES;
constexpr int HY_ZP_OFF = HY_GC_OFF + 2 * HY_GCH;
static_assert(HY_ZP_OFF + 64 <= 147456, "hyena LDS map");

__device__ __forceinline__ void hy_short4(const unsigned short* row, int n0, float w0, float w1, float w2, float bias, float (&o)[4]) {
    const uint2 w = *(const uint2*)(row + n0);
    const float e0 = bflo(w.x), e1 = bfhi(w.x), e2 = bflo(w.y), e3 = bfhi(w.y);
    const float pvl = bf2f(row[n0 > 0 ? n0 - 1 : 0]), nxl = bf2f(row[(n0 + 4 < S) ? n0 + 4 : S - 1]);
    const float pv = n0 > 0 ? pvl : 0.f, nx = (n0 + 4 < S) ? nxl : 0.f;
    o[0] = pv * w0 + e0 * w1 + e1 * w2 + bias; o[1] = e0 * w0 + e1 * w1 + e2 * w2 + bias;
    o[2] = e1 * w0 + e2 * w1 + e3 * w2 + bias; o[3] = e2 * w0 + e3 * w1 + nx * w2 + bias;
}
constexpr int HY_STG_OFF = HY_ZP_OFF + 64;
static_assert(HY_STG_OFF + 8192 <= 147456 - 64, "hyena LDS map (staging)");
__device__ __forceinline__ v4u hy_load_taps(const unsigned short* GFf, const unsigned short* GFb, int o, int c) { const int tid = ltid(); return *(const v4u*)((tid < 256 ? GFf : GFb) + ((size_t)o * HYC + c) * S + (tid & 255) * 8); }
__device__ __forceinline__ void hy_fill_filter(LAS unsigned char* lds, v4u w0, v4u w1) {
    const int tid = ltid();
#pragma unroll 1
    for (int ch = 0; ch < 2; ++ch) {
        const v4u w = ch ? w1 : w0;
        __syncthreads();
        *(LAS v4u*)(lds + HY_STG_OFF + tid * 16) = w;
        __syncthreads();
        const LAS unsigned short* F = (const LAS unsigned short*)(lds + HY_STG_OFF);
        const LAS unsigned short* Bw = F + S;
#pragma unroll 1
        for (int gi = tid; gi < 4 * 1026; gi += 512) {
            const int s = gi / 1026, q = gi % 1026;
            unsigned e[4];
#pragma unroll
            for (int k = 0; k < 4; ++k) { const int x = 4 * (q - 512) - s + k; const int ax = x < 0 ? -x : x; const int cx = ax > 2047 ? 2047 : ax;
                const unsigned v = (x <= 0) ? F[cx] : Bw[cx]; e[k] = (ax > 2047) ? 0u : v; }
            u32x2 wv; wv.x = e[0] | (e[1] << 16); wv.y = e[2] | (e[3] << 16);
            *(LAS u32x2*)(lds + HY_GC_OFF + ch * HY_GCH + s * HY_GSTRIDE + q * 8) = wv;
        }
    }
}
__device__ __forceinline__ void hy_conv_mfma(LAS unsigned char* lds, int wave, int lane, f32x16 (&acc)[2][2]) {
    const int r = lane & 31, hh = lane >> 5, ch = wave >> 2, cg = wave & 3;
#pragma unroll
    for (int a = 0; a < 2; ++a)
#pragma unroll
        for (int b = 0; b < 2; ++b)
#pragma unroll
            for (int i = 0; i < 16; ++i) acc[a][b][i] = 0.f;
    const int a_base = HY_GC_OFF + ch * HY_GCH + (r & 3) * HY_GSTRIDE + (512 + 2 * hh - (r >> 2)) * 8;
    const int b_base = ((ch * 8 + (r & 7)) * HY_ROWV + 64 * (8 * cg + (r >> 3)) + 8 * hh) * 2;
    const int dlo = 8 * cg - 31, dhi = 8 * cg + 7;
#pragma unroll 1
    for (int dl = dlo; dl <= dhi; ++dl) {
        const int sh = -128 * dl;
        bf16x8 A[2][4];
#pragma unroll
        for (int mh = 0; mh < 2; ++mh)
#pragma unroll
            for (int ks = 0; ks < 4; ++ks) {
                const LAS unsigned char* p = lds + (a_base + sh + (4 * ks - 8 * mh) * 8);
                const u32x2 lo = *(const LAS u32x2*)p, hi = *(const LAS u32x2*)(p + 8);
                u32x4 w; w.x = lo.x; w.y = lo.y; w.z = hi.x; w.w = hi.y;
                A[mh][ks] = __builtin_bit_cast(bf16x8, w);
            }
#pragma unroll
        for (int sub = 0; sub < 2; ++sub) {
            if (dl >= 8 * cg + 4 * sub - 31 && dl <= 8 * cg + 4 * sub + 3) {
                const int J = 8 * cg + 4 * sub + (r >> 3) - dl;
                const bool ok = (unsigned)J < 32u;
#pragma unroll
                for (int ks = 0; ks < 4; ++ks) {
                    const int addr = ok ? (b_base + sh + 512 * sub + 32 * ks) : HY_ZP_OFF;
                    const bf16x8 Bf = *(const LAS bf16x8*)(lds + addr);
                    acc[0][sub] = __builtin_amdgcn_mfma_f32_32x32x16_bf16(A[0][ks], Bf, acc[0][sub], 0, 0, 0);
                    acc[1][sub] = __builtin_amdgcn_mfma_f32_32x32x16_bf16(A[1][ks], Bf, acc[1][sub], 0, 0, 0);
                }
            }
        }
    }
}
__device__ __forceinline__ void hy_epilogue(LAS unsigned char* lds, int wave, int lane, const f32x16 (&acc)[2][2], const unsigned short* HYT, int gate_row, float w0, float w1, float w2, float bias, float skip) {
    const int r = lane & 31, hh = lane >> 5, ch = wave >> 2, cg = wave & 3, b = r & 7;
    const unsigned short* grow = HYT + (size_t)gate_row * T + (size_t)b * S;
#pragma unroll
    for (int mh = 0; mh < 2; ++mh)
#pragma unroll
        for (int sub = 0; sub < 2; ++sub)
#pragma unroll
            for (int qd = 0; qd < 4; ++qd) {
                const int I = 8 * cg + 4 * sub + (r >> 3), n0 = 64 * I + 32 * mh + 8 * qd + 4 * hh;
                float g[4]; hy_short4(grow, n0, w0, w1, w2, bias, g);
                LAS u32x2* vp = (LAS u32x2*)(lds + ((ch * 8 + b) * HY_ROWV + n0) * 2);
                const u32x2 vw = *vp;
                const float y0 = acc[mh][sub][4 * qd], y1 = acc[mh][sub][4 * qd + 1], y2 = acc[mh][sub][4 * qd + 2], y3 = acc[mh][sub][4 * qd + 3];
                u32x2 ow;
                ow.x = pk2(g[0] * (y0 + skip * bflo(vw.x)), g[1] * (y1 + skip * bfhi(vw.x)));
                ow.y = pk2(g[2] * (y2 + skip * bflo(vw.y)), g[3] * (y3 + skip * bfhi(vw.y)));
                *vp = ow;
            }
}
__device__ __forceinline__ void hy_unit(int cp, LAS unsigned char* lds, const unsigned short* HYT, const unsigned short* GFf, const unsigned short* GFb,
                                        const float* conv_w, const float* conv_b, const float* skip, unsigned short* MIXb) {
    const int tid = ltid(), lane = tid & 63, wave = __builtin_amdgcn_readfirstlane(tid >> 6);
    const int c0 = 2 * cp;
    if (tid < 16) ((LAS unsigned*)(lds + HY_ZP_OFF))[tid] = 0u;
    const v4u tp00 = hy_load_taps(GFf, GFb, 0, c0), tp01 = hy_load_taps(GFf, GFb, 0, c0 + 1), tp10 = hy_load_taps(GFf, GFb, 1, c0), tp11 = hy_load_taps(GFf, GFb, 1, c0 + 1);
#pragma unroll
    for (int it = 0; it < 8; ++it) {
        const int chunk = it * 512 + tid, ch = chunk >> 11, rem = chunk & 2047, b = rem >> 8, pos0 = (rem & 255) * 8;
        const int c = c0 + ch;
        const float w0 = conv_w[c], w1 = conv_w[HY_IN + c], w2 = conv_w[2 * HY_IN + c], bias = conv_b[c];
        const unsigned short* row = HYT + (size_t)c * T + (size_t)b * S;
        float o0[4], o1[4];
        hy_short4(row, pos0, w0, w1, w2, bias, o0); hy_short4(row, pos0 + 4, w0, w1, w2, bias, o1);
        v4u w; w.x = pk2(o0[0], o0[1]); w.y = pk2(o0[2], o0[3]); w.z = pk2(o1[0], o1[1]); w.w = pk2(o1[2], o1[3]);
        *(LAS v4u*)(lds + ((ch * 8 + b) * HY_ROWV + pos0) * 2) = w;
    }
    hy_fill_filter(lds, tp00, tp01);
    __syncthreads();
    f32x16 acc[2][2];
    hy_conv_mfma(lds, wave, lane, acc);
    __syncthreads();
    {
        const int c = c0 + (wave >> 2), gc = 512 + c;
        hy_epilogue(lds, wave, lane, acc, HYT, gc, conv_w[gc], conv_w[HY_IN + gc], conv_w[2 * HY_IN + gc], conv_b[gc], skip[c]);
    }
    hy_fill_filter(lds, tp10, tp11);
    __syncthreads();
    hy_conv_mfma(lds, wave, lane, acc);
    __syncthreads();
    {
        const int c = c0 + (wave >> 2), gc = 1024 + c;
        hy_epilogue(lds, wave, lane, acc, HYT, gc, conv_w[gc], conv_w[HY_IN + gc], conv_w[2 * HY_IN + gc], conv_b[gc], skip[HYC + c]);
    }
    __syncthreads();
#pragma unroll 1
    for (int t = tid; t < T; t += 512) {
        const int b = t >> 11, pos = t & 2047;
        const unsigned lo = *(const LAS unsigned short*)(lds + ((0 * 8 + b) * HY_ROWV + pos) * 2);
        const unsigned hi = *(const LAS unsigned short*)(lds + ((1 * 8 + b) * HY_ROWV + pos) * 2);
        *(unsigned*)(MIXb + (size_t)t * D + c0) = lo | (hi << 16);
    }
    __syncthreads();
}


typedef __bf16 bf2_t __attribute__((ext_vector_type(2)));
__device__ __forceinline__ int crow32(int i, int hh) { return (i & 3) + 8 * (i >> 2) + 4 * hh; }
constexpr int AT_KT_BYTES = 8192, AT_VT_BYTES = 8192, AT_BUF_BYTES = AT_KT_BYTES + AT_VT_BYTES;
typedef short s16x4_t __attribute__((ext_vector_type(4)));
constexpr int AT_TAB_OFF = 6 * AT_BUF_BYTES;
constexpr int AT_ST_OFF = 40960;
struct AtTile { const unsigned short* K; const unsigned short* V; int pitch; int row0, rstride, rmin, rmax; };

template <class Pol>
__device__ __forceinline__ void attn_unit(Pol& pol, LAS unsigned char* lds) {
    const int tid = ltid(), lane = tid & 63, r = lane & 31, hh = lane >> 5;
    const int skey = tid >> 3, sc = tid & 7;
    const int tq = (lane & 15) >> 2, tp = lane & 3, tblk = (lane >> 4) & 1;
    bf16x8 Qf[4];
    { const unsigned short* qp = pol.qptr(r);
#pragma unroll
      for (int ks = 0; ks < 4; ++ks) Qf[ks] = *(const bf16x8*)(qp + 16 * ks + 8 * hh); }
    f32x16 O[2];
#pragma unroll
    for (int dt = 0; dt < 2; ++dt)
#pragma unroll
        for (int i = 0; i < 16; ++i) O[dt][i] = 0.f;
    float Ls = 0.f;
    if constexpr (Pol::PRE) pol.pre(O, Qf, lds, r, hh);
    const int nt = pol.ntiles();
    u32x4 kA, vA, kB, vB;
    auto g_load = [&](int j, u32x4& kreg, u32x4& vreg) { const AtTile t = pol.tile(j); int row = t.row0 + skey * t.rstride; row = row < t.rmin ? t.rmin : (row > t.rmax ? t.rmax : row);
        kreg = *(const u32x4*)(t.K + (size_t)row * t.pitch + sc * 8); vreg = *(const u32x4*)(t.V + (size_t)row * t.pitch + sc * 8); };
    auto l_store = [&](int buf, int jt, u32x4 kreg, u32x4 vreg) { LAS unsigned char* kt = lds + buf * AT_BUF_BYTES; LAS unsigned char* vt = kt + AT_KT_BYTES;
        if constexpr (Pol::KSCALE) { const float c = pol.kscale(jt, skey);
            kreg.x = pkbf(bflo(kreg.x) * c, bfhi(kreg.x) * c); kreg.y = pkbf(bflo(kreg.y) * c, bfhi(kreg.y) * c); kreg.z = pkbf(bflo(kreg.z) * c, bfhi(kreg.z) * c); kreg.w = pkbf(bflo(kreg.w) * c, bfhi(kreg.w) * c); }
        *(LAS u32x4*)(kt + skey * 128 + ((sc ^ (skey & 7)) * 16)) = kreg;
        *(LAS u32x4*)(vt + skey * 128 + ((sc ^ (((skey >> 1) & 1) << 2)) * 16)) = vreg; };
    auto compute = [&](int j, int buf) {
        if (pol.active(j)) {
            const LAS unsigned char* kt = lds + buf * AT_BUF_BYTES; const LAS unsigned char* vt = kt + AT_KT_BYTES;
            f32x16 Sx[2];
#pragma unroll
            for (int kh = 0; kh < 2; ++kh) {
#pragma unroll
                for (int i = 0; i < 16; ++i) Sx[kh][i] = 0.f;
                const int key = kh * 32 + r;
#pragma unroll
                for (int ks = 0; ks < 4; ++ks) { const bf16x8 A = *(const LAS bf16x8*)(kt + key * 128 + (((2 * ks + hh) ^ (key & 7)) * 16));
                    Sx[kh] = __builtin_amdgcn_mfma_f32_32x32x16_bf16(A, Qf[ks], Sx[kh], 0, 0, 0); }
            }
            bf16x8 Pf[2][2];
            pol.scores(Sx, j, hh, Ls);
#pragma unroll
            for (int kh = 0; kh < 2; ++kh) {
                float pv[16];
#pragma unroll
                for (int i = 0; i < 16; ++i) pv[i] = Sx[kh][i];
#pragma unroll
                for (int s = 0; s < 2; ++s) { u32x4 w; w.x = pkbf(pv[8 * s], pv[8 * s + 1]); w.y = pkbf(pv[8 * s + 2], pv[8 * s + 3]); w.z = pkbf(pv[8 * s + 4], pv[8 * s + 5]); w.w = pkbf(pv[8 * s + 6], pv[8 * s + 7]);
                    Pf[kh][s] = __builtin_bit_cast(bf16x8, w); }
            }
#pragma unroll
            for (int dt = 0; dt < 2; ++dt)
#pragma unroll
                for (int kh = 0; kh < 2; ++kh)
#pragma unroll
                    for (int s = 0; s < 2; ++s) {
                        const int key_lo = kh * 32 + 16 * s + 4 * hh + tq, cch = (4 * dt + 2 * tblk + (tp >> 1)) ^ (((tq >> 1) & 1) << 2);
                        const LAS unsigned char* ap = vt + key_lo * 128 + cch * 16 + (tp & 1) * 8;
                        const s16x4_t lo = __builtin_amdgcn_ds_read_tr16_b64_v4i16((LAS s16x4_t*)ap), hi = __builtin_amdgcn_ds_read_tr16_b64_v4i16((LAS s16x4_t*)(ap + 8 * 128));
                        const bf16x8 A = __builtin_shufflevector(lo, hi, 0, 1, 2, 3, 4, 5, 6, 7);
                        O[dt] = __builtin_amdgcn_mfma_f32_32x32x16_bf16(A, Pf[kh][s], O[dt], 0, 0, 0); }
        } };
    if constexpr (Pol::RESIDENT) {
        constexpr int NT = Pol::NT;
        const int nt = pol.ntiles();
        u32x4 kr[NT], vr[NT];
#pragma unroll
        for (int j = 0; j < NT; ++j) g_load(j < nt ? j : nt - 1, kr[j], vr[j]);
#pragma unroll 1
        for (int b0 = 0; b0 < nt; b0 += NT) {
            __syncthreads();
#pragma unroll
            for (int j = 0; j < NT; ++j) l_store(j, b0 + j, kr[j], vr[j]);
            if (b0 + NT < nt) {
#pragma unroll
                for (int j = 0; j < NT; ++j) { const int jn = b0 + NT + j; g_load(jn < nt ? jn : nt - 1, kr[j], vr[j]); }
            }
            __syncthreads();
#pragma unroll 1
            for (int j = 0; j < NT; ++j) if (b0 + j < nt) compute(b0 + j, j);
        }
        Ls += __shfl_xor(Ls, 32);
        pol.finish(O, Ls, r, hh);
        return;
    }
    g_load(0, kA, vA); l_store(0, 0, kA, vA);
    if (nt > 1) g_load(1, kA, vA);
    __syncthreads();
#pragma unroll 1
    for (int j = 0; j < nt; j += 2) {
        if (j + 2 < nt) g_load(j + 2, kB, vB);
        compute(j, j & 1);
        if (j + 1 < nt) l_store((j + 1) & 1, j + 1, kA, vA);
        __syncthreads();
        if (j + 1 >= nt) break;
        if (j + 3 < nt) g_load(j + 3, kA, vA);
        compute(j + 1, (j + 1) & 1);
        if (j + 2 < nt) l_store((j + 2) & 1, j + 2, kB, vB);
        __syncthreads();
    }
    Ls += __shfl_xor(Ls, 32);
    pol.finish(O, Ls, r, hh);
}

__device__ __forceinline__ void ret_kv_unit(int item, const unsigned short* RET, const float* log_decay, float* LT, LAS unsigned char* lds) {
    const int tid = ltid(), lane = tid & 63, wave = __builtin_amdgcn_readfirstlane(tid >> 6), r = lane & 31, hh = lane >> 5;
    const int tq = (lane & 15) >> 2, tp = lane & 3, tblk = (lane >> 4) & 1;
    const int b = item >> 6, h = (item >> 3) & 7, c = item & 7;
    const float lgf2 = -expf(log_decay[h]) * 1.4426950408889634f, lgb2 = -expf(log_decay[8 + h]) * 1.4426950408889634f;
    {
        const int key = tid >> 1, ch0 = (tid & 1) * 4, skey = key & 63;
        const unsigned short* kp = RET + (size_t)(b * S + c * 256 + key) * 2048 + 512 + h * 64 + ch0 * 8;
        const float ff = __builtin_amdgcn_exp2f(lgf2 * (float)(255 - key)), fb = __builtin_amdgcn_exp2f(lgb2 * (float)key);
        u32x4 kr[4], vr[4];
#pragma unroll
        for (int i = 0; i < 4; ++i) { kr[i] = ((const u32x4*)kp)[i]; vr[i] = ((const u32x4*)(kp + 512))[i]; }
#pragma unroll
        for (int i = 0; i < 4; ++i) { const int so = (key >> 6) * 8192 + skey * 128 + (((ch0 + i) ^ (((skey >> 1) & 1) << 2)) * 16);
            const unsigned x = kr[i].x, y = kr[i].y, z = kr[i].z, w = kr[i].w;
            u32x4 kf, kb; kf.x = pkbf(bflo(x) * ff, bfhi(x) * ff); kf.y = pkbf(bflo(y) * ff, bfhi(y) * ff); kf.z = pkbf(bflo(z) * ff, bfhi(z) * ff); kf.w = pkbf(bflo(w) * ff, bfhi(w) * ff);
            kb.x = pkbf(bflo(x) * fb, bfhi(x) * fb); kb.y = pkbf(bflo(y) * fb, bfhi(y) * fb); kb.z = pkbf(bflo(z) * fb, bfhi(z) * fb); kb.w = pkbf(bflo(w) * fb, bfhi(w) * fb);
            *(LAS u32x4*)(lds + so) = kf; *(LAS u32x4*)(lds + 32768 + so) = kb; *(LAS u32x4*)(lds + 65536 + so) = vr[i]; }
    }
    __syncthreads();
    const int dir = wave >> 2, eb = (wave >> 1) & 1, db = wave & 1;
    const LAS unsigned char* kt = lds + dir * 32768; const LAS unsigned char* vt = lds + 65536;
    f32x16 acc;
#pragma unroll
    for (int i = 0; i < 16; ++i) acc[i] = 0.f;
    const int swz = ((tq >> 1) & 1) << 2;
#pragma unroll
    for (int st = 0; st < 4; ++st)
#pragma unroll
        for (int g = 0; g < 4; ++g) {
            const int key_lo = 16 * g + 4 * hh + tq;
            const LAS unsigned char* ap = kt + st * 8192 + key_lo * 128 + (((4 * eb + 2 * tblk + (tp >> 1)) ^ swz) * 16) + (tp & 1) * 8;
            const LAS unsigned char* bp = vt + st * 8192 + key_lo * 128 + (((4 * db + 2 * tblk + (tp >> 1)) ^ swz) * 16) + (tp & 1) * 8;
            const s16x4_t alo = __builtin_amdgcn_ds_read_tr16_b64_v4i16((LAS s16x4_t*)ap), ahi = __builtin_amdgcn_ds_read_tr16_b64_v4i16((LAS s16x4_t*)(ap + 8 * 128));
            const s16x4_t blo = __builtin_amdgcn_ds_read_tr16_b64_v4i16((LAS s16x4_t*)bp), bhi = __builtin_amdgcn_ds_read_tr16_b64_v4i16((LAS s16x4_t*)(bp + 8 * 128));
            const bf16x8 A = __builtin_shufflevector(alo, ahi, 0, 1, 2, 3, 4, 5, 6, 7), B = __builtin_shufflevector(blo, bhi, 0, 1, 2, 3, 4, 5, 6, 7);
            acc = __builtin_amdgcn_mfma_f32_32x32x16_bf16(A, B, acc, 0, 0, 0); }
    float* out = LT + ((size_t)item * 2 + dir) * 4096 + (32 * db + r) * 64 + 32 * eb + 4 * hh;
#pragma unroll
    for (int g = 0; g < 4; ++g) *(float4*)(out + 8 * g) = make_float4(acc[4 * g], acc[4 * g + 1], acc[4 * g + 2], acc[4 * g + 3]);
    __syncthreads();
}
struct RetPol {
    const unsigned short* RET; const float* gn_gain; unsigned short* MIXb; const float* LT; int b, h, q0; float lgf2, lgb2; int qpos;
    __device__ __forceinline__ void init(int unit, const unsigned short* RET_, const float* log_decay, const float* gn, unsigned short* MIXb_, const float* LT_) {
        RET = RET_; gn_gain = gn; MIXb = MIXb_; LT = LT_; b = unit >> 6; h = (unit >> 3) & 7; q0 = (unit & 7) * 256;
        lgf2 = -expf(log_decay[h]) * 1.4426950408889634f; lgb2 = -expf(log_decay[8 + h]) * 1.4426950408889634f;
        qpos = q0 + (ltid() >> 6) * 32 + (ltid() & 31);
    }
    __device__ __forceinline__ const unsigned short* qptr(int) const { return RET + (size_t)(b * S + qpos) * 2048 + h * 64; }
    __device__ __forceinline__ int ntiles() const { return 4; }
    __device__ __forceinline__ AtTile tile(int j) const { return AtTile{RET + 512 + h * 64, RET + 1024 + h * 64, 2048, b * S + q0 + 64 * j, 1, 0, T - 1}; }
    __device__ __forceinline__ bool active(int) const { return true; }
    static constexpr bool KSCALE = false, PRE = true, RESIDENT = false;
    __device__ __forceinline__ float kscale(int, int) const { return 1.0f; }
    __device__ __forceinline__ void scores(f32x16 (&Sx)[2], int j, int hh, float&) const {
        const int qk = qpos - q0 - 64 * j;
#pragma unroll
        for (int kh = 0; kh < 2; ++kh)
#pragma unroll
            for (int i = 0; i < 16; ++i) { const int diff = qk - (kh * 32 + crow32(i, hh)); const float e = diff >= 0 ? lgf2 * (float)diff : -lgb2 * (float)diff;
                const float sv = Sx[kh][i]; Sx[kh][i] = sv * __builtin_amdgcn_exp2f(e); }
    }
    __device__ __forceinline__ void pre(f32x16 (&O)[2], const bf16x8 (&Qf)[4], LAS unsigned char* lds, int r, int hh) const {
        LAS unsigned char* st = lds + AT_ST_OFF;
        {   const int tid = ltid(), d = tid >> 3, ech = tid & 7, c = q0 >> 8;
            const float* base = LT + (size_t)((b * 8 + h) * 8) * 8192 + d * 64 + ech * 8;
            float4 af0 = make_float4(0.f, 0.f, 0.f, 0.f), af1 = af0, ab0 = af0, ab1 = af0;
#pragma unroll
            for (int k = 1; k < 8; ++k) { const int cp = (c + k) & 7; const bool bw = cp > c; const int dist = bw ? cp - c : c - cp;
                const float w = __builtin_amdgcn_exp2f((bw ? lgb2 : lgf2) * (float)(256 * dist - 255)), wf = bw ? 0.f : w, wb = bw ? w : 0.f;
                const float4* p = (const float4*)(base + (size_t)(cp * 2 + (bw ? 1 : 0)) * 4096); const float4 x0 = p[0], x1 = p[1];
                af0.x = fmaf(wf, x0.x, af0.x); af0.y = fmaf(wf, x0.y, af0.y); af0.z = fmaf(wf, x0.z, af0.z); af0.w = fmaf(wf, x0.w, af0.w);
                af1.x = fmaf(wf, x1.x, af1.x); af1.y = fmaf(wf, x1.y, af1.y); af1.z = fmaf(wf, x1.z, af1.z); af1.w = fmaf(wf, x1.w, af1.w);
                ab0.x = fmaf(wb, x0.x, ab0.x); ab0.y = fmaf(wb, x0.y, ab0.y); ab0.z = fmaf(wb, x0.z, ab0.z); ab0.w = fmaf(wb, x0.w, ab0.w);
                ab1.x = fmaf(wb, x1.x, ab1.x); ab1.y = fmaf(wb, x1.y, ab1.y); ab1.z = fmaf(wb, x1.z, ab1.z); ab1.w = fmaf(wb, x1.w, ab1.w); }
            u32x4 wfv, wbv; wfv.x = pkbf(af0.x, af0.y); wfv.y = pkbf(af0.z, af0.w); wfv.z = pkbf(af1.x, af1.y); wfv.w = pkbf(af1.z, af1.w);
            wbv.x = pkbf(ab0.x, ab0.y); wbv.y = pkbf(ab0.z, ab0.w); wbv.z = pkbf(ab1.x, ab1.y); wbv.w = pkbf(ab1.z, ab1.w);
            const int so = d * 128 + ((ech ^ (d & 7)) * 16);
            *(LAS u32x4*)(st + so) = wfv; *(LAS u32x4*)(st + 8192 + so) = wbv; }
        __syncthreads();
#pragma unroll
        for (int dir = 0; dir < 2; ++dir) {
            const float qs = dir ? __builtin_amdgcn_exp2f(lgb2 * (float)(q0 + 255 - qpos)) : __builtin_amdgcn_exp2f(lgf2 * (float)(qpos - q0));
#pragma unroll
            for (int ks = 0; ks < 4; ++ks) { const u32x4 qw = __builtin_bit_cast(u32x4, Qf[ks]); const unsigned x = qw.x, y = qw.y, z = qw.z, w = qw.w;
                u32x4 sw; sw.x = pkbf(bflo(x) * qs, bfhi(x) * qs); sw.y = pkbf(bflo(y) * qs, bfhi(y) * qs); sw.z = pkbf(bflo(z) * qs, bfhi(z) * qs); sw.w = pkbf(bflo(w) * qs, bfhi(w) * qs);
                const bf16x8 Qs = __builtin_bit_cast(bf16x8, sw);
#pragma unroll
                for (int dt = 0; dt < 2; ++dt) { const int row = 32 * dt + r;
                    const bf16x8 A = *(const LAS bf16x8*)(st + dir * 8192 + row * 128 + (((2 * ks + hh) ^ (row & 7)) * 16));
                    O[dt] = __builtin_amdgcn_mfma_f32_32x32x16_bf16(A, Qs, O[dt], 0, 0, 0); } }
        }
    }
    __device__ __forceinline__ void finish(const f32x16 (&O)[2], float, int, int hh) const {
        float ss = 0.f;
#pragma unroll
        for (int dt = 0; dt < 2; ++dt)
#pragma unroll
            for (int i = 0; i < 16; ++i) ss = fmaf(O[dt][i], O[dt][i], ss);
        ss += __shfl_xor(ss, 32);
        const float rs = 1.0f / sqrtf(ss * (1.0f / 64.0f) + EPS);
        const size_t t = (size_t)b * S + qpos;
#pragma unroll
        for (int dt = 0; dt < 2; ++dt)
#pragma unroll
            for (int qd = 0; qd < 4; ++qd) { const int d = 32 * dt + 8 * qd + 4 * hh;
                const uint2 gw = *(const uint2*)(RET + t * 2048 + 1536 + h * 64 + d);
                const float4 gg = *(const float4*)(gn_gain + h * 64 + d);
                const float g0 = bflo(gw.x), g1 = bfhi(gw.x), g2 = bflo(gw.y), g3 = bfhi(gw.y);
                const float o0 = g0 / (1.0f + __expf(-g0)) * (O[dt][4 * qd] * rs * gg.x), o1 = g1 / (1.0f + __expf(-g1)) * (O[dt][4 * qd + 1] * rs * gg.y);
                const float o2 = g2 / (1.0f + __expf(-g2)) * (O[dt][4 * qd + 2] * rs * gg.z), o3 = g3 / (1.0f + __expf(-g3)) * (O[dt][4 * qd + 3] * rs * gg.w);
                uint2 ow; ow.x = pkbf(o0, o1); ow.y = pkbf(o2, o3);
                *(uint2*)(MIXb + t * D + 512 + h * 64 + d) = ow; }
    }
};

struct NaPol {
    static constexpr bool KSCALE = false, PRE = false, RESIDENT = true; static constexpr int NT = 6;
    __device__ __forceinline__ void scores(f32x16 (&Sx)[2], int j, int hh, float& Ls) const {
#pragma unroll
        for (int kh = 0; kh < 2; ++kh)
#pragma unroll
            for (int i = 0; i < 16; ++i) { const float sv = Sx[kh][i]; const float pvv = score(sv, kh * 32 + crow32(i, hh), j); Sx[kh][i] = pvv; Ls += pvv; }
    }
    const unsigned short* PJ; unsigned short* MIXb; const LAS float* btab; int b, h, g4, kr_lo, nt_, qrow, qcol, r0, c0;
    __device__ __forceinline__ void init(int unit, const unsigned short* PJ_, unsigned short* MIXb_, const LAS float* btab_) {
        PJ = PJ_; MIXb = MIXb_; btab = btab_; b = unit >> 6; h = (unit >> 3) & 7; g4 = unit & 7;
        const int w = ltid() >> 6;
        qrow = 4 * g4 + (w >> 1); qcol = (w & 1) * 32 + (ltid() & 31);
        r0 = qrow - 4; r0 = r0 < 0 ? 0 : (r0 > 24 ? 24 : r0);
        c0 = qcol - 8; c0 = c0 < 0 ? 0 : (c0 > 48 ? 48 : c0);
        int lo = 4 * g4 - 4; lo = lo < 0 ? 0 : (lo > 24 ? 24 : lo);
        int hi = 4 * g4 + 3 - 4; hi = hi < 0 ? 0 : (hi > 24 ? 24 : hi);
        kr_lo = lo; nt_ = hi + 7 - lo + 1;
    }
    __device__ __forceinline__ const unsigned short* qptr(int) const { return PJ + (size_t)(b * S + qrow * 64 + qcol) * ODD_IN + h * 64; }
    __device__ __forceinline__ int ntiles() const { return nt_; }
    __device__ __forceinline__ AtTile tile(int j) const { return AtTile{PJ + 512 + h * 64, PJ + 1024 + h * 64, ODD_IN, b * S + (kr_lo + j) * 64, 1, 0, T - 1}; }
    __device__ __forceinline__ bool active(int j) const { const int kr = kr_lo + j; const int rr = __builtin_amdgcn_readfirstlane(r0); return kr >= rr && kr <= rr + 7; }
    __device__ __forceinline__ float score(float s, int kk, int j) const {
        const int kr = kr_lo + j; const bool valid = (kk >= c0) && (kk < c0 + 16);
        int ci = kk - qcol + 15; ci = ci < 0 ? 0 : (ci > 30 ? 30 : ci);
        const float bias = btab[(kr - qrow + 7) * 31 + ci];
        return valid ? __builtin_amdgcn_exp2f((s + bias) * 1.4426950408889634f) : 0.f; }
    __device__ __forceinline__ void finish(const f32x16 (&O)[2], float L, int, int hh) const {
        const float il = 1.0f / L; const size_t t = (size_t)b * S + qrow * 64 + qcol;
#pragma unroll
        for (int dt = 0; dt < 2; ++dt)
#pragma unroll
            for (int qd = 0; qd < 4; ++qd) { const int d = 32 * dt + 8 * qd + 4 * hh;
                *(unsigned*)((unsigned char*)MIXb + t * D + h * 64 + d) = pk4_fp8(O[dt][4 * qd] * il, O[dt][4 * qd + 1] * il, O[dt][4 * qd + 2] * il, O[dt][4 * qd + 3] * il); }
    }
};

template <int DIL>
struct DilPolB {
    static constexpr bool KSCALE = false, PRE = false, RESIDENT = true; static constexpr int NT = (DIL == 16 ? 4 : 6);
    __device__ __forceinline__ void scores(f32x16 (&Sx)[2], int j, int hh, float& Ls) const {
#pragma unroll
        for (int kh = 0; kh < 2; ++kh)
#pragma unroll
            for (int i = 0; i < 16; ++i) { const float sv = Sx[kh][i]; const float pvv = score(sv, kh * 32 + crow32(i, hh), j); Sx[kh][i] = pvv; Ls += pvv; }
    }
    const unsigned short* PJ; unsigned short* MIXb; float* PO_w; float* PL_w; const float* PO1; const float* PO2; const float* PL1; const float* PL2;
    int b, h, cls, qsub, wqs, ks0, unit_cls0;
    static constexpr int LS = S / DIL;
    __device__ __forceinline__ void init(int unit, const unsigned short* PJ_, unsigned short* MIXb_, float* PO_w_, float* PL_w_, const float* PO1_, const float* PO2_, const float* PL1_, const float* PL2_) {
        PJ = PJ_; MIXb = MIXb_; PO_w = PO_w_; PL_w = PL_w_; PO1 = PO1_; PO2 = PO2_; PL1 = PL1_; PL2 = PL2_;
        b = unit >> 6; h = (unit >> 3) & 7; const int sub = unit & 7; const int w = ltid() >> 6, r = ltid() & 31;
        if (DIL == 1) { cls = 0; unit_cls0 = 0; wqs = sub * 256 + w * 32; ks0 = sub * 256 - 64; }
        else if (DIL == 4) { cls = sub >> 1; unit_cls0 = cls; wqs = (sub & 1) * 256 + w * 32; ks0 = (sub & 1) * 256 - 64; }
        else { unit_cls0 = 2 * sub; cls = 2 * sub + (w >> 2); wqs = 32 * (w & 3); ks0 = 0; }
        qsub = wqs + r;
    }
    __device__ __forceinline__ int qtok() const { return b * S + DIL * qsub + cls; }
    __device__ __forceinline__ const unsigned short* qptr(int) const { return PJ + (size_t)qtok() * ODD_IN + 1536 + h * 64; }
    __device__ __forceinline__ int ntiles() const { return DIL == 16 ? 4 : 6; }
    __device__ __forceinline__ int tcls(int j) const { return DIL == 16 ? unit_cls0 + (j >> 1) : unit_cls0; }
    __device__ __forceinline__ int tks(int j) const { return DIL == 16 ? 64 * (j & 1) : ks0 + 64 * j; }
    __device__ __forceinline__ AtTile tile(int j) const { return AtTile{PJ + 2048 + h * 64, PJ + 2560 + h * 64, ODD_IN, b * S + DIL * tks(j) + tcls(j), DIL, b * S, b * S + S - 1}; }
    __device__ __forceinline__ bool active(int j) const { const int k0 = tks(j); const int wl = __builtin_amdgcn_readfirstlane(wqs), wc = __builtin_amdgcn_readfirstlane(cls);
        return (tcls(j) == wc) && (k0 <= wl + 31 + 64) && (k0 + 63 >= wl - 64) && (k0 + 63 >= 0) && (k0 < LS); }
    __device__ __forceinline__ float score(float s, int kk, int j) const { const int ksub = tks(j) + kk, diff = qsub - ksub, ad = diff < 0 ? -diff : diff;
        const bool valid = (ksub >= 0) && (ksub < LS) && (ad <= 64);
        return valid ? __builtin_amdgcn_exp2f(s * 1.4426950408889634f) : 0.f; }
    __device__ __forceinline__ void finish(const f32x16 (&O)[2], float L, int, int hh) const {
        const size_t th = (size_t)qtok() * 8 + h;
        if (DIL != 16) {
            if (hh == 0) PL_w[th] = L;
#pragma unroll
            for (int dt = 0; dt < 2; ++dt)
#pragma unroll
                for (int qd = 0; qd < 4; ++qd) { const int d = 32 * dt + 8 * qd + 4 * hh;
                    uint2 pw; pw.x = pkbf(O[dt][4 * qd], O[dt][4 * qd + 1]); pw.y = pkbf(O[dt][4 * qd + 2], O[dt][4 * qd + 3]); *(uint2*)((unsigned short*)PO_w + th * 64 + d) = pw; }
        } else {
            const float il = 1.0f / (L + PL1[th] + PL2[th]);
#pragma unroll
            for (int dt = 0; dt < 2; ++dt)
#pragma unroll
                for (int qd = 0; qd < 4; ++qd) { const int d = 32 * dt + 8 * qd + 4 * hh;
                    const uint2 aw = *(const uint2*)((const unsigned short*)PO1 + th * 64 + d), cw = *(const uint2*)((const unsigned short*)PO2 + th * 64 + d);
                    *(unsigned*)((unsigned char*)MIXb + (size_t)qtok() * D + 512 + h * 64 + d) = pk4_fp8((O[dt][4 * qd] + bflo(aw.x) + bflo(cw.x)) * il, (O[dt][4 * qd + 1] + bfhi(aw.x) + bfhi(cw.x)) * il,
                                                                                                                   (O[dt][4 * qd + 2] + bflo(aw.y) + bflo(cw.y)) * il, (O[dt][4 * qd + 3] + bfhi(aw.y) + bfhi(cw.y)) * il); }
        }
    }
};

__device__ __forceinline__ void p0_transpose_item(const float* W, int K, int N, bf16* WT, const float* kscale, LAS float* scr, int item, int lane) {
    const int nblk = N / 32, kb = item / nblk, nb = item % nblk, k0 = 64 * kb, n0 = 32 * nb;
    { float wv[32];
#pragma unroll
      for (int i = 0; i < 32; ++i) { const int kk = 2 * i + (lane >> 5); wv[i] = __builtin_nontemporal_load(W + (size_t)(k0 + kk) * N + n0 + (lane & 31)); }
#pragma unroll
      for (int i = 0; i < 32; ++i) { const int kk = 2 * i + (lane >> 5); float w = wv[i]; if (kscale) w *= kscale[k0 + kk]; scr[kk * 33 + (lane & 31)] = w; } }
    asm volatile("s_waitcnt lgkmcnt(0)" ::: "memory");
    const int c = lane & 7;
#pragma unroll
    for (int j = 0; j < 4; ++j) { const int n = (lane >> 3) + 8 * j; const LAS float* s = scr + (8 * c) * 33 + n;
        v4u o; o.x = pk2(s[0 * 33], s[1 * 33]); o.y = pk2(s[2 * 33], s[3 * 33]); o.z = pk2(s[4 * 33], s[5 * 33]); o.w = pk2(s[6 * 33], s[7 * 33]);
        *(v4u*)(WT + (size_t)(n0 + n) * K + k0 + 8 * c) = o; }
    asm volatile("s_waitcnt lgkmcnt(0)" ::: "memory");
}

__device__ __forceinline__ void p0_transpose_item_f8(const float* W, int K, int N, unsigned char* WT8, LAS float* scr, int item, int lane) {
    const int nblk = N / 32, kb = item / nblk, nb = item % nblk, k0 = 64 * kb, n0 = 32 * nb;
    { float wv[32];
#pragma unroll
      for (int i = 0; i < 32; ++i) { const int kk = 2 * i + (lane >> 5); wv[i] = __builtin_nontemporal_load(W + (size_t)(k0 + kk) * N + n0 + (lane & 31)); }
#pragma unroll
      for (int i = 0; i < 32; ++i) { const int kk = 2 * i + (lane >> 5); scr[kk * 33 + (lane & 31)] = wv[i] * W8_SCALE; } }
    asm volatile("s_waitcnt lgkmcnt(0)" ::: "memory");
    const int c = lane & 7;
#pragma unroll
    for (int j = 0; j < 4; ++j) { const int n = (lane >> 3) + 8 * j; const LAS float* sp = scr + (8 * c) * 33 + n;
        uint2 o; o.x = pk4_fp8(sp[0 * 33], sp[1 * 33], sp[2 * 33], sp[3 * 33]); o.y = pk4_fp8(sp[4 * 33], sp[5 * 33], sp[6 * 33], sp[7 * 33]);
        *(uint2*)(WT8 + (size_t)(n0 + n) * K + k0 + 8 * c) = o; }
    asm volatile("s_waitcnt lgkmcnt(0)" ::: "memory");
}

#define XB_TMO      128
#define XB_XCNT(j)  (256  + 64 * (j))
#define XB_XSUB(j)  (1280 + 64 * (j))
#define XB_XGEN(j)  (2304 + 64 * (j))
#define XB_TOP      3328
#define XB_TOPGEN   3392
#define XCD_BAR_WORDS 3456
#define XB_SPIN_CAP (1u << 18)

__device__ __forceinline__ unsigned xb_ld(unsigned* p)              { return __hip_atomic_load(p, __ATOMIC_RELAXED, __HIP_MEMORY_SCOPE_AGENT); }
__device__ __forceinline__ unsigned xb_add(unsigned* p, unsigned v) { return __hip_atomic_fetch_add(p, v, __ATOMIC_RELAXED, __HIP_MEMORY_SCOPE_AGENT); }
__device__ __forceinline__ unsigned xb_xcc_id() { return (unsigned)__builtin_amdgcn_s_getreg((3 << 11) | 20) & 0xFu; }
#define XB_SPIN(cond, bar) do { unsigned _sp = 0; while (cond) { __builtin_amdgcn_s_sleep(1); \
    if ((++_sp & 255u) == 0u) { if (xb_ld(&(bar)[XB_TMO])) break; if (_sp > XB_SPIN_CAP) { atomicAdd(&(bar)[XB_TMO], 1u); break; } } } } while (0)

struct XcdBarrier {
    unsigned* bar; unsigned x;
    volatile LAS unsigned* st;
};

__device__ __forceinline__ XcdBarrier xcd_barrier_post(unsigned* bar, volatile LAS unsigned* st) {
    XcdBarrier b; b.bar = bar; b.x = xb_xcc_id(); b.st = st;
    if (ltid() == 0) (void)xb_add(&bar[XB_XCNT(b.x)], 1u);
    return b;
}
__device__ __forceinline__ void xcd_barrier_complete(unsigned* bar, unsigned x, unsigned& nloc, unsigned& nx) {
    const unsigned G = gridDim.x * gridDim.y * gridDim.z;
    unsigned sum, cnt, mine, sp = 0u;
    for (;;) {
        sum = 0u; cnt = 0u; mine = 0u;
#pragma unroll
        for (unsigned j = 0; j < 16; ++j) { const unsigned c = xb_ld(&bar[XB_XCNT(j)]); sum += c; cnt += (c > 0u) ? 1u : 0u; mine = (j == x) ? c : mine; }
        if (sum == G) break;
        __builtin_amdgcn_s_sleep(1);
        if ((++sp & 255u) == 0u) { if (xb_ld(&bar[XB_TMO])) break; if (sp > XB_SPIN_CAP) { atomicAdd(&bar[XB_TMO], 1u); break; } }
    }
    nloc = mine > 0u ? mine : 1u; nx = cnt > 0u ? cnt : 1u;
}

__device__ __forceinline__ void xcd_barrier(const XcdBarrier& b) {
    asm volatile("s_waitcnt vmcnt(0)" ::: "memory");
    __syncthreads();
    if (ltid() == 0) {
        unsigned* bar = b.bar;
        __builtin_amdgcn_s_waitcnt(0);
        unsigned nloc = b.st[0], nx = b.st[1];
        if (nloc == 0u) { xcd_barrier_complete(bar, b.x, nloc, nx); b.st[0] = nloc; b.st[1] = nx; }
        const unsigned old = xb_add(&bar[XB_XSUB(b.x)], 1u);
        const unsigned gen = old / nloc;
        if (old + 1u == (gen + 1u) * nloc) {
            __builtin_amdgcn_fence(__ATOMIC_RELEASE, "agent");
            asm volatile("s_waitcnt vmcnt(0)" ::: "memory");
            const unsigned og = xb_add(&bar[XB_TOP], 1u);
            const unsigned tg = og / nx;
            if (og + 1u == (tg + 1u) * nx) xb_add(&bar[XB_TOPGEN], 1u);
            else XB_SPIN(xb_ld(&bar[XB_TOPGEN]) == tg, bar);
            __builtin_amdgcn_fence(__ATOMIC_ACQUIRE, "agent");
            xb_add(&bar[XB_XGEN(b.x)], 1u);
            asm volatile("s_waitcnt vmcnt(0)" ::: "memory");
        } else {
            XB_SPIN(xb_ld(&bar[XB_XGEN(b.x)]) == gen, bar);
            __builtin_amdgcn_fence(__ATOMIC_ACQUIRE, "agent");
            asm volatile("s_waitcnt vmcnt(0)" ::: "memory");
        }
    }
    __syncthreads();
}

struct Params {
    const float* in[27];
    float* out; char* ws;
};

#define LOOPVB(nvb, call) do { int tid = ltid() & 255, half = ltid() >> 8; asm volatile("" : "+v"(tid), "+v"(half)); float* smem = (float*)(lds + half * 16384); (void)smem; for (int vb = blockIdx.x * 2 + half; vb < (nvb); vb += gridDim.x * 2) { call; } } while (0)
#define PHASE(nvb, call) do { LOOPVB(nvb, call); xcd_barrier(bar); } while (0)
#define GEMMP(A_, B_, N_, C_, R_) do { pg8::Gemm g{A_, B_, T, N_, D}; pg8::StaticOrder So; So.init(T, N_, (int)gridDim.x, (int)blockIdx.x); pg8::EpiF32R E{C_, N_, R_}; \
        pg8::gemm_phase<pg8::EpiF32R, pg8::StaticOrder, true, true>((PG8_LAS unsigned char*)lds, g, So, E); xcd_barrier(bar); } while (0)

#define GEMMB(A_, B_, N_, O_) do { pg8::Gemm g{A_, B_, T, N_, D}; pg8::StaticOrder So; So.init(T, N_, (int)gridDim.x, (int)blockIdx.x); pg8::EpiBf16<0> E{O_, N_, nullptr, 0, 0, 1.f}; \
        pg8::gemm_phase<pg8::EpiBf16<0>, pg8::StaticOrder, true, true>((PG8_LAS unsigned char*)lds, g, So, E); xcd_barrier(bar); } while (0)

#define UMAP(u_) ((gridDim.x == 256) ? ((((u_) & 7) * 8 + ((u_) >> 8) * 4 + (((u_) >> 6) & 3)) * 8 + (((u_) >> 3) & 7)) : (u_))
__global__ void __launch_bounds__(512, 2) fwd_megakernel(Params p) {
    extern __shared__ __attribute__((aligned(16))) unsigned char lds[];
    { volatile LAS unsigned* st0 = (volatile LAS unsigned*)((LAS unsigned char*)lds + 147456 - 64); if (ltid() < 16) st0[ltid()] = 0u; }
    __syncthreads();
    const XcdBarrier bar = xcd_barrier_post((unsigned*)p.ws, (volatile LAS unsigned*)((LAS unsigned char*)lds + 147456 - 64));
    const float* x = p.in[0]; const float* mix_gain = p.in[1]; const float* ffn_gain = p.in[2]; const float* ev_w_in = p.in[3]; const float* ev_w_out = p.in[4];
    const float* hy_conv_w = p.in[5]; const float* hy_conv_b = p.in[6]; const float* fw1 = p.in[7]; const float* fb1 = p.in[8]; const float* fw2 = p.in[9];
    const float* fb2 = p.in[10]; const float* fw3 = p.in[11]; const float* fb3 = p.in[12]; const float* fw_out = p.in[13]; const float* hy_freq = p.in[14];
    const float* hy_skip = p.in[15]; const float* ret_log_decay = p.in[16]; const float* ret_gn_gain = p.in[17]; const float* od_w_in = p.in[18]; const float* od_w_out = p.in[19];
    const float* na_qk_gain = p.in[20]; const float* na_rpb = p.in[21]; const float* dil_qk_gain = p.in[22]; const float* peer_w_q = p.in[23]; const float* peer_sub_keys = p.in[24];
    const float* peer_u = p.in[25]; const float* peer_v = p.in[26];
    float* XS = p.out;
    char* ws = p.ws; size_t off = 65536;
    auto carve = [&](size_t bytes) { char* q = ws + off; off += (bytes + 255) & ~(size_t)255; return q; };
    float* Z = (float*)carve((size_t)T * 512 * 4);
    float* RSS0 = (float*)carve((size_t)T * 16 * 4); float* RSS1 = (float*)carve((size_t)T * 16 * 4);
    bf16* PROJ = (bf16*)carve((size_t)T * EVEN_IN * 2);
    float* UC = (float*)carve((size_t)T * HY_IN * 4);
    float* MIX = (float*)carve((size_t)T * D * 4);
    float* FILT = (float*)carve((size_t)2 * 2 * S * HYC * 4);
    bf16* EXP = (bf16*)carve((size_t)T * 128 * 2);
    float* GATE = (float*)carve((size_t)T * 128 * 4);
    bf16* SKB = (bf16*)carve((size_t)2 * 8 * 2 * 128 * 64 * 2);
    float2* CS = (float2*)carve((size_t)S * 32 * 8);
    unsigned char* UB = (unsigned char*)carve((size_t)2 * 16384 * D);
    unsigned char* VB = (unsigned char*)carve((size_t)2 * 16384 * D);
    bf16* WT_in0 = (bf16*)carve((size_t)EVEN_IN * D * 2);
    bf16* WT_out0 = (bf16*)carve((size_t)D * D * 2);
    bf16* WT_in1 = (bf16*)carve((size_t)ODD_IN * D * 2);
    bf16* WT_out1 = (bf16*)carve((size_t)D * D * 2);
    bf16* WT_q0 = (bf16*)carve((size_t)D * D * 2);
    bf16* WT_q1 = (bf16*)carve((size_t)D * D * 2);
    bf16* Ab = (bf16*)UC;
    bf16* Qb = Ab + (size_t)T * D;
    bf16* XB = Qb + (size_t)T * D;

#define WV_SETUP const int lane = ltid() & 63; const int wave = __builtin_amdgcn_readfirstlane(ltid() >> 6); const int gw = blockIdx.x * 8 + wave, NGW = gridDim.x * 8; \
    LAS float* wscr = (LAS float*)((LAS unsigned char*)lds + wave * 16384); (void)lane; (void)gw; (void)NGW; (void)wscr;

    bf16* GFf = (bf16*)FILT; bf16* GFb = GFf + (size_t)2 * HYC * S;
    bf16* HYT = PROJ; bf16* RET = PROJ + (size_t)HY_IN * T;
    {
        WV_SETUP
        if (wave < P0_NFW) {
            for (int it = blockIdx.x; it < S / 8; it += gridDim.x) hy_filters_wave(it, wave, lane, wscr, fw1, fb1, fw2, fb2, fw3, fb3, fw_out, hy_freq, GFf, GFb);
            const size_t g0 = (size_t)(blockIdx.x * P0_NFW + wave) * 64 + lane, G0 = (size_t)gridDim.x * (P0_NFW * 64);
            for (size_t i = g0; i < (size_t)S * 32; i += G0) { const int pos = (int)(i >> 5), fi = (int)(i & 31);
                const float inv = powf(10000.0f, -(float)(2 * fi) / 64.0f); const float ang = (float)pos * inv; CS[i] = make_float2(cosf(ang), sinf(ang)); }
            for (size_t i = g0; i < (size_t)2 * 8 * 2 * 128 * 64 / 8; i += G0) {
                const float4 a = ((const float4*)peer_sub_keys)[2 * i], b = ((const float4*)peer_sub_keys)[2 * i + 1]; v4u w; w.x = pk2(a.x, a.y); w.y = pk2(a.z, a.w); w.z = pk2(b.x, b.y); w.w = pk2(b.z, b.w); ((v4u*)SKB)[i] = w; }
        } else {
            const int gw7 = blockIdx.x * (8 - P0_NFW) + (wave - P0_NFW), NGW7 = gridDim.x * (8 - P0_NFW);
            for (int r0 = gw7 * 2; r0 < T; r0 += NGW7 * 2) {
                float4 v[2][4]; float ss[2];
#pragma unroll
                for (int q = 0; q < 2; ++q)
#pragma unroll
                    for (int j = 0; j < 4; ++j) { typedef float f4nt __attribute__((ext_vector_type(4))); const f4nt t4 = __builtin_nontemporal_load((const f4nt*)(x + (size_t)(r0 + q) * D) + lane + 64 * j); v[q][j] = make_float4(t4.x, t4.y, t4.z, t4.w); }
#pragma unroll
                for (int q = 0; q < 2; ++q) { float s = 0.f;
#pragma unroll
                    for (int j = 0; j < 4; ++j) s += (v[q][j].x * v[q][j].x + v[q][j].y * v[q][j].y) + (v[q][j].z * v[q][j].z + v[q][j].w * v[q][j].w);
                    ss[q] = 1.0f / sqrtf(wave_sum(s) * (1.0f / D) + EPS); }
#pragma unroll
                for (int j = 0; j < 4; ++j) { const float4 g = ((const float4*)mix_gain)[lane + 64 * j];
#pragma unroll
                    for (int q = 0; q < 2; ++q) { uint2 w; w.x = pkbf(v[q][j].x * ss[q] * g.x, v[q][j].y * ss[q] * g.y); w.y = pkbf(v[q][j].z * ss[q] * g.z, v[q][j].w * ss[q] * g.w);
                        ((uint2*)(Ab + (size_t)(r0 + q) * D))[lane + 64 * j] = w; } }
            }
            constexpr int I_IN0 = (D / 64) * (EVEN_IN / 32), I_SQ = (D / 64) * (D / 32), I_IN1 = (D / 64) * (ODD_IN / 32);
            constexpr int NITEMS = I_IN0 + I_IN1 + 4 * I_SQ;
            for (int it = gw7; it < NITEMS; it += NGW7) {
                int r = it;
                if (r < I_IN0) { p0_transpose_item(ev_w_in, D, EVEN_IN, WT_in0, nullptr, wscr, r, lane); continue; } r -= I_IN0;
                if (r < I_IN1) { p0_transpose_item_f8(od_w_in, D, ODD_IN, (unsigned char*)WT_in1, wscr, r, lane); continue; } r -= I_IN1;
                if (r < I_SQ) { p0_transpose_item(ev_w_out, D, D, WT_out0, nullptr, wscr, r, lane); continue; } r -= I_SQ;
                if (r < I_SQ) { p0_transpose_item_f8(od_w_out, D, D, (unsigned char*)WT_out1, wscr, r, lane); continue; } r -= I_SQ;
                if (r < I_SQ) { p0_transpose_item(peer_w_q, D, D, WT_q0, ffn_gain, wscr, r, lane); continue; } r -= I_SQ;
                p0_transpose_item(peer_w_q + (size_t)D * D, D, D, WT_q1, ffn_gain + D, wscr, r, lane);
            }
            const size_t gt = (size_t)gw7 * 64 + lane, GT = (size_t)NGW7 * 64;
#pragma unroll 8
            for (size_t pidx = gt; pidx < (size_t)2 * 16384 * D / 8; pidx += GT) {
                typedef float f4nt __attribute__((ext_vector_type(4)));
                const f4nt a0v = __builtin_nontemporal_load((const f4nt*)peer_u + 2 * pidx), a1v = __builtin_nontemporal_load((const f4nt*)peer_u + 2 * pidx + 1);
                float4 a0 = make_float4(a0v.x, a0v.y, a0v.z, a0v.w), a1 = make_float4(a1v.x, a1v.y, a1v.z, a1v.w);
                const float4* gq = (const float4*)(ffn_gain + (pidx >= (size_t)16384 * D / 8 ? D : 0) + (size_t)((pidx * 8) & (D - 1))); const float4 g0 = gq[0], g1 = gq[1];
                a0.x *= g0.x; a0.y *= g0.y; a0.z *= g0.z; a0.w *= g0.w; a1.x *= g1.x; a1.y *= g1.y; a1.z *= g1.z; a1.w *= g1.w;
                ((unsigned*)UB)[pidx] = pk8_fp4(a0, a1, U8_SCALE);
                const f4nt c0v = __builtin_nontemporal_load((const f4nt*)peer_v + 2 * pidx), c1v = __builtin_nontemporal_load((const f4nt*)peer_v + 2 * pidx + 1);
                const float4 c0 = make_float4(c0v.x, c0v.y, c0v.z, c0v.w), c1 = make_float4(c1v.x, c1v.y, c1v.z, c1v.w);
                ((unsigned*)VB)[pidx] = pk8_fp4(c0, c1, V8_SCALE);
            }
        }
    }
    xcd_barrier(bar);
    {
        pg8::Gemm g{WT_in0, Ab, HY_IN, T, D}; pg8::StaticOrder So; So.init(HY_IN, T, (int)gridDim.x, (int)blockIdx.x); pg8::EpiBf16<0> E{HYT, T, nullptr, 0, 0, 1.f};
        pg8::gemm_phase<pg8::EpiBf16<0>, pg8::StaticOrder, true, true>((PG8_LAS unsigned char*)lds, g, So, E);
    }
    {
        pg8::Gemm g{Ab, WT_in0 + (size_t)HY_IN * D, T, 2048, D}; pg8::StaticOrder So; So.init(T, 2048, (int)gridDim.x, (int)blockIdx.x); pg8::EpiHead<0> E{RET, 2048, nullptr, nullptr, (const float*)CS, S - 1, EPS, 1.0f};
        pg8::gemm_phase<pg8::EpiHead<0>, pg8::StaticOrder, true, true>((PG8_LAS unsigned char*)lds, g, So, E);
    }
    xcd_barrier(bar);
    for (int u = blockIdx.x; u < NB * 8 * 8; u += gridDim.x) ret_kv_unit(UMAP(u), RET, ret_log_decay, Z, (LAS unsigned char*)lds);
    xcd_barrier(bar);
    for (int u = blockIdx.x; u < HYC / 2; u += gridDim.x) { const int cp = (gridDim.x == 256) ? ((u & 7) * 32 + (u >> 3)) : u;
        hy_unit(cp, (LAS unsigned char*)lds, HYT, GFf, GFb, hy_conv_w, hy_conv_b, hy_skip, Ab); }
    for (int u = blockIdx.x; u < NB * 8 * 8; u += gridDim.x) { RetPol P; P.init(UMAP(u), RET, ret_log_decay, ret_gn_gain, Ab, Z); attn_unit(P, (LAS unsigned char*)lds); }
    xcd_barrier(bar);
    { pg8::Gemm g{Ab, WT_out0, T, D, D}; pg8::StaticOrder So; So.init(T, D, (int)gridDim.x, (int)blockIdx.x); pg8::EpiResXB<false> E{x, D, XB, RSS0, 1.0f};
      pg8::gemm_phase<pg8::EpiResXB<false>, pg8::StaticOrder, true, true>((PG8_LAS unsigned char*)lds, g, So, E); xcd_barrier(bar); }
    { pg8::Gemm g{XB, WT_q0, T, D, D}; pg8::StaticOrder So; So.init(T, D, (int)gridDim.x, (int)blockIdx.x); EpiQSel E{RSS0, 1.0f / D, EPS, SKB, EXP, GATE}; pg8::Unit uu;
      for (int i = 0; So.next(i, uu); ++i) { const OneUnit Su{uu}; pg8::gemm_phase<EpiQSel, OneUnit, true, true>((PG8_LAS unsigned char*)lds, g, Su, E); }
      xcd_barrier(bar); }
    { WV_SETUP
    for (int t = gw; t < T; t += NGW) peer_gather_token(XB, RSS0, UB, VB, EXP, GATE, XS, mix_gain + D, Ab, t, lane, wscr); }
    xcd_barrier(bar);
    { pg8::Gemm g{Ab, WT_in1, T, ODD_IN, D}; pg8::StaticOrder So; So.init(T, ODD_IN, (int)gridDim.x, (int)blockIdx.x); pg8::EpiHead<1> E{PROJ, ODD_IN, na_qk_gain, dil_qk_gain, (const float*)CS, S - 1, EPS, 1.0f / W8_SCALE};
      pg8::gemm_phase<pg8::EpiHead<1>, pg8::StaticOrder, true, false, true>((PG8_LAS unsigned char*)lds, g, So, E); xcd_barrier(bar); }
    for (int u = blockIdx.x; u < NB * 8 * 8; u += gridDim.x) {
        LAS float* tab = (LAS float*)((LAS unsigned char*)lds + AT_TAB_OFF);
        const int um = UMAP(u);
        __syncthreads();
        if (ltid() < 15 * 31) tab[ltid()] = na_rpb[((um >> 3) & 7) * (15 * 31) + ltid()];
        NaPol P; P.init(um, PROJ, Ab, tab); attn_unit(P, (LAS unsigned char*)lds);
    }
    {
        float* PO1 = MIX; float* PO2 = MIX + (size_t)T * 512; float* PL1 = Z; float* PL2 = Z + (size_t)T * 8;
        for (int u = blockIdx.x; u < NB * 8 * 8; u += gridDim.x) { DilPolB<1> P; P.init(UMAP(u), PROJ, Ab, PO1, PL1, nullptr, nullptr, nullptr, nullptr); attn_unit(P, (LAS unsigned char*)lds); }
        for (int u = blockIdx.x; u < NB * 8 * 8; u += gridDim.x) { DilPolB<4> P; P.init(UMAP(u), PROJ, Ab, PO2, PL2, nullptr, nullptr, nullptr, nullptr); attn_unit(P, (LAS unsigned char*)lds); }
        xcd_barrier(bar);
        for (int u = blockIdx.x; u < NB * 8 * 8; u += gridDim.x) { DilPolB<16> P; P.init(UMAP(u), PROJ, Ab, nullptr, nullptr, PO1, PO2, PL1, PL2); attn_unit(P, (LAS unsigned char*)lds); }
    }
    xcd_barrier(bar);
    { pg8::Gemm g{Ab, WT_out1, T, D, D}; pg8::StaticOrder So; So.init(T, D, (int)gridDim.x, (int)blockIdx.x); pg8::EpiResXB<true> E{XB, D, XB, RSS1, 1.0f / W8_SCALE};
      pg8::gemm_phase<pg8::EpiResXB<true>, pg8::StaticOrder, true, false, true>((PG8_LAS unsigned char*)lds, g, So, E); xcd_barrier(bar); }
    { pg8::Gemm g{XB, WT_q1, T, D, D}; pg8::StaticOrder So; So.init(T, D, (int)gridDim.x, (int)blockIdx.x); EpiQSel E{RSS1, 1.0f / D, EPS, SKB + (size_t)8 * 2 * 128 * 64, EXP, GATE}; pg8::Unit uu;
      for (int i = 0; So.next(i, uu); ++i) { const OneUnit Su{uu}; pg8::gemm_phase<EpiQSel, OneUnit, true, true>((PG8_LAS unsigned char*)lds, g, Su, E); }
      xcd_barrier(bar); }
    { WV_SETUP
    for (int t = gw; t < T; t += NGW) peer_gather_token(XB, RSS1, UB + (size_t)16384 * (D / 2), VB + (size_t)16384 * (D / 2), EXP, GATE, XS, nullptr, nullptr, t, lane, wscr); }
}
}

extern "C" void kernel_launch(void* const* d_in, const int* in_sizes, int n_in, void* d_out, int out_size, void* d_ws, size_t ws_size, hipStream_t stream) {
    static int grid_blocks = 0;
    if (!grid_blocks) {
        int dev = 0, cus = 0;
        (void)hipGetDevice(&dev);
        (void)hipDeviceGetAttribute(&cus, hipDeviceAttributeMultiprocessorCount, dev);
        (void)hipFuncSetAttribute((const void*)fwd_megakernel, hipFuncAttributeMaxDynamicSharedMemorySize, LDS_BYTES);
        int per_cu = 0;
        if (hipOccupancyMaxActiveBlocksPerMultiprocessor(&per_cu, (const void*)fwd_megakernel, 512, (size_t)LDS_BYTES) != hipSuccess) per_cu = 1;
        (void)per_cu;
        grid_blocks = cus;
    }
    Params p{};
    for (int i = 0; i < 27; ++i) p.in[i] = (const float*)d_in[i];
    p.out = (float*)d_out; p.ws = (char*)d_ws;
    (void)hipMemsetAsync(d_ws, 0, 65536, stream);
    hipLaunchKernelGGL(fwd_megakernel, dim3(grid_blocks), dim3(512), LDS_BYTES, stream, p);
}
```

Before: 1.351 ms.

## Overlap PEER table conversion with Hyena, use MFMA FP8 gather, float top-k sort

This bundles several unrelated changes. The PEER top-k selection now sorts raw floats with fmax/fmin networks and an optimal 16-element sorting network. The PEER gather dot products move to scaled FP8/FP4 MFMA with an exp-based GELU. Half of the second-layer PEER weight conversion is hidden inside the Hyena convolution loop. The retention projection is reordered so some blocks run KV units immediately instead of waiting at a barrier. It also precomputes the neighbourhood-attention bias offsets with a log2e-scaled table, and replaces the acquire fences in the barrier with a buffer_inv. Together these aim to cut ALU, memory and barrier time, but add precision risk from FP8 activations and memory-ordering risk in the barrier.

```diff
diff --git a/kernel.hip b/kernel.hip
--- a/kernel.hip
+++ b/kernel.hip
@@ -321,10 +321,10 @@
 typedef unsigned v4u __attribute__((ext_vector_type(4)));
 constexpr int LDS_BYTES = 147456;
 __device__ __forceinline__ unsigned f2bf(float f) { unsigned u = __builtin_bit_cast(unsigned, f); return (u + 0x7fffu + ((u >> 16) & 1u)) >> 16; }
-__device__ __forceinline__ unsigned pk2(float lo, float hi) { return f2bf(lo) | (f2bf(hi) << 16); }
 typedef __bf16 bf2_t_ __attribute__((ext_vector_type(2)));
 typedef float f32x2_t_ __attribute__((ext_vector_type(2)));
 __device__ __forceinline__ unsigned pkbf(float lo, float hi) { f32x2_t_ v; v.x = lo; v.y = hi; return __builtin_bit_cast(unsigned, __builtin_convertvector(v, bf2_t_)); }
+__device__ __forceinline__ unsigned pk2(float lo, float hi) { return pkbf(lo, hi); }
 __device__ __forceinline__ float bf2f(unsigned short b) { return __builtin_bit_cast(float, (unsigned)b << 16); }
 __device__ __forceinline__ float bflo(unsigned w) { return __builtin_bit_cast(float, w << 16); }
 __device__ __forceinline__ float bfhi(unsigned w) { return __builtin_bit_cast(float, w & 0xffff0000u); }
@@ -372,6 +372,35 @@
 #pragma unroll
             for (int i = 0; i < N; ++i) { const int l = i ^ j; if (l > i) { if ((i & k) == 0) ce_desc(a[i], a[l]); else ce_desc(a[l], a[i]); } }
 }
+__device__ __forceinline__ void ce_desc(float& a, float& b) { const float hi = __builtin_fmaxf(a, b), lo = __builtin_fminf(a, b); a = hi; b = lo; }
+template <int N> __device__ __forceinline__ void bitonic_sort_desc(float (&a)[N]) {
+#pragma unroll
+    for (int k = 2; k <= N; k <<= 1)
+#pragma unroll
+        for (int j = k >> 1; j >= 1; j >>= 1)
+#pragma unroll
+            for (int i = 0; i < N; ++i) { const int l = i ^ j; if (l > i) { if ((i & k) == 0) ce_desc(a[i], a[l]); else ce_desc(a[l], a[i]); } }
+}
+__device__ __forceinline__ void top16_merge(float (&a)[16], const float (&b)[16]) {
+#pragma unroll
+    for (int i = 0; i < 16; ++i) a[i] = __builtin_fmaxf(a[i], b[15 - i]);
+#pragma unroll
+    for (int j = 8; j >= 1; j >>= 1)
+#pragma unroll
+        for (int i = 0; i < 16; ++i) { const int l = i ^ j; if (l > i) ce_desc(a[i], a[l]); }
+}
+__device__ __forceinline__ void sort16_desc(float (&a)[16]) {
+    ce_desc(a[0], a[13]); ce_desc(a[1], a[12]); ce_desc(a[2], a[15]); ce_desc(a[3], a[14]); ce_desc(a[4], a[8]); ce_desc(a[5], a[6]); ce_desc(a[7], a[11]); ce_desc(a[9], a[10]);
+    ce_desc(a[0], a[5]); ce_desc(a[1], a[7]); ce_desc(a[2], a[9]); ce_desc(a[3], a[4]); ce_desc(a[6], a[13]); ce_desc(a[8], a[14]); ce_desc(a[10], a[15]); ce_desc(a[11], a[12]);
+    ce_desc(a[0], a[1]); ce_desc(a[2], a[3]); ce_desc(a[4], a[5]); ce_desc(a[6], a[8]); ce_desc(a[7], a[9]); ce_desc(a[10], a[11]); ce_desc(a[12], a[13]); ce_desc(a[14], a[15]);
+    ce_desc(a[0], a[2]); ce_desc(a[1], a[3]); ce_desc(a[4], a[10]); ce_desc(a[5], a[11]); ce_desc(a[6], a[7]); ce_desc(a[8], a[9]); ce_desc(a[12], a[14]); ce_desc(a[13], a[15]);
+    ce_desc(a[1], a[2]); ce_desc(a[3], a[12]); ce_desc(a[4], a[6]); ce_desc(a[5], a[7]); ce_desc(a[8], a[10]); ce_desc(a[9], a[11]); ce_desc(a[13], a[14]);
+    ce_desc(a[1], a[4]); ce_desc(a[2], a[6]); ce_desc(a[5], a[8]); ce_desc(a[7], a[10]); ce_desc(a[9], a[13]); ce_desc(a[11], a[14]);
+    ce_desc(a[2], a[4]); ce_desc(a[3], a[6]); ce_desc(a[9], a[12]); ce_desc(a[11], a[13]);
+    ce_desc(a[3], a[5]); ce_desc(a[6], a[8]); ce_desc(a[7], a[9]); ce_desc(a[10], a[12]);
+    ce_desc(a[3], a[4]); ce_desc(a[5], a[6]); ce_desc(a[7], a[8]); ce_desc(a[9], a[10]); ce_desc(a[11], a[12]);
+    ce_desc(a[6], a[7]); ce_desc(a[8], a[9]);
+}
 __device__ __forceinline__ void top16_merge(int (&a)[16], const int (&b)[16]) {
 #pragma unroll
     for (int i = 0; i < 16; ++i) a[i] = a[i] > b[15 - i] ? a[i] : b[15 - i];
@@ -408,31 +437,31 @@
                 const bf16x8 kf = *(const bf16x8*)(SKB + ((size_t)((h * 2 + p) * 128 + kt * 32 + r32)) * 64 + ks * 16 + hh * 8);
                 acc[kt] = __builtin_amdgcn_mfma_f32_32x32x16_bf16(kf, qf[ks], acc[kt], 0, 0, 0);
             }
-        int g[4][16];
+        float g[4][16];
 #pragma unroll
         for (int kt = 0; kt < 4; ++kt)
 #pragma unroll
             for (int i = 0; i < 16; ++i) {
                 const unsigned key = (unsigned)(kt * 32 + (i & 3) + 8 * (i >> 2)) + 4u * (unsigned)hh;
                 const float av = acc[kt][i];
-                g[kt][i] = f2sort(__uint_as_float((__float_as_uint(av) & ~127u) | key));
+                g[kt][i] = __uint_as_float((__float_as_uint(av) & ~127u) | key);
             }
 #pragma unroll
-        for (int kt = 0; kt < 4; ++kt) bitonic_sort_desc(g[kt]);
+        for (int kt = 0; kt < 4; ++kt) sort16_desc(g[kt]);
         top16_merge(g[0], g[1]); top16_merge(g[2], g[3]); top16_merge(g[0], g[2]);
-        int pb[16];
+        float pb[16];
 #pragma unroll
         for (int i = 0; i < 16; ++i) pb[i] = __shfl_xor(g[0][i], 32);
         top16_merge(g[0], pb);
 #pragma unroll
-        for (int i = 0; i < 16; ++i) scr[(p * 16 + i) * 64 + lane] = sort2f(g[0][i]);
+        for (int i = 0; i < 16; ++i) scr[(p * 16 + i) * 64 + lane] = g[0][i];
     }
     float ta[16], tb[16];
 #pragma unroll
     for (int i = 0; i < 16; ++i) { ta[i] = scr[i * 64 + lane]; tb[i] = scr[(16 + i) * 64 + lane]; }
-    int cand[32];
-#pragma unroll
-    for (int i = 25; i < 32; ++i) cand[i] = (int)0x80000000;
+    float cand[32];
+#pragma unroll
+    for (int i = 25; i < 32; ++i) cand[i] = -__builtin_inff();
     {
         int c = 0;
 #pragma unroll
@@ -441,7 +470,7 @@
             for (int bq = 0; bq < 16; ++bq) {
                 if ((a + 1) * (bq + 1) <= 16) {
                     const float sum = ta[a] + tb[bq];
-                    const int packed = f2sort(__uint_as_float((__float_as_uint(sum) & ~255u) | (unsigned)(a * 16 + bq)));
+                    const float packed = __uint_as_float((__float_as_uint(sum) & ~255u) | (unsigned)(a * 16 + bq));
                     if ((c & 1) == 0) cand[c >> 1] = packed;
                     else cand[c >> 1] = hh ? packed : cand[c >> 1];
                     ++c;
@@ -449,7 +478,7 @@
             }
     }
     bitonic_sort_desc(cand);
-    int top[16], pb2[16];
+    float top[16], pb2[16];
 #pragma unroll
     for (int i = 0; i < 16; ++i) { top[i] = cand[i]; pb2[i] = __shfl_xor(cand[i], 32); }
     top16_merge(top, pb2);
@@ -457,7 +486,7 @@
         float gs[16]; unsigned es[16];
 #pragma unroll
         for (int i = 0; i < 16; ++i) {
-            const float gv = sort2f(top[i]); const unsigned bits = __float_as_uint(gv);
+            const float gv = top[i]; const unsigned bits = __float_as_uint(gv);
             const unsigned ka = __float_as_uint(scr[((bits >> 4) & 15u) * 64 + lane]) & 127u, kb = __float_as_uint(scr[(16 + (bits & 15u)) * 64 + lane]) & 127u;
             gs[i] = gv; es[i] = ka * 128u + kb;
         }
@@ -500,6 +529,18 @@
 struct OneUnit {
     pg8::Unit u0;
     __device__ __forceinline__ bool next(int k, pg8::Unit& u) const { if (k != 0) return false; u = u0; return true; }
+    __device__ __forceinline__ void a_ready(const pg8::Unit&) const {}
+    __device__ __forceinline__ void done(const pg8::Unit&) const {}
+};
+
+struct RetOrder {
+    int c;
+    __device__ __forceinline__ bool next(int i, pg8::Unit& u) const {
+        if (i >= 2) return false;
+        const int k = (c & 127) >> 3;
+        u.pm = (c & 7) * 8 + (k >> 1);
+        u.pn = (c >= 128) ? (i == 0 ? 2 : 4) + (k & 1) : (i == 0 ? 0 : 6) + (k & 1);
+        return true; }
     __device__ __forceinline__ void a_ready(const pg8::Unit&) const {}
     __device__ __forceinline__ void done(const pg8::Unit&) const {}
 };
@@ -513,45 +554,44 @@
     return w; }
 __device__ __forceinline__ void peer_gather_token(const unsigned short* XNb, const float* rowss, const unsigned char* U8, const unsigned char* V8, const unsigned short* EXPi, const float* GATEi, float* XS, const float* ngain, unsigned short* Hn, int t, int lane, LAS float* scr) {
     asm volatile("" : "+v"(lane));
-    const int eg = lane >> 3, seg = lane & 7;
+    typedef int v8i_t __attribute__((ext_vector_type(8)));
+    const int r16 = lane & 15, q4 = lane >> 4;
     LAS float* wact = scr;
+    LAS unsigned short* ids16 = (LAS unsigned short*)(scr + 128);
+    LAS float* gl = scr + 256;
+    LAS unsigned char* x8 = (LAS unsigned char*)(scr + 512);
     const unsigned idw = ((const unsigned*)(EXPi + (size_t)t * 128))[lane];
-    const float gt_e = GATEi[(size_t)t * 128 + 2 * lane], gt_o = GATEi[(size_t)t * 128 + 2 * lane + 1];
+    const float2 gt2 = *(const float2*)(GATEi + (size_t)t * 128 + 2 * lane);
     float rs_;
     { const float4* rp = (const float4*)(rowss + (size_t)t * 16); const float4 p0 = rp[0], p1 = rp[1], p2 = rp[2], p3 = rp[3];
       rs_ = (((p0.x + p0.y) + (p0.z + p0.w)) + ((p1.x + p1.y) + (p1.z + p1.w))) + (((p2.x + p2.y) + (p2.z + p2.w)) + ((p3.x + p3.y) + (p3.z + p3.w))); }
     const float xsc = (1.0f / sqrtf(rs_ * (1.0f / D) + EPS)) * (1.0f / U8_SCALE);
-    u32x4 xr[4][4];
-#pragma unroll
-    for (int i = 0; i < 4; ++i) { const unsigned short* xp = XNb + (size_t)t * D + (i * 8 + seg) * 32;
-#pragma unroll
-        for (int q = 0; q < 4; ++q) xr[i][q] = *(const u32x4*)(xp + 8 * q); }
-    auto gid = [&](int g) -> unsigned { const unsigned w = (unsigned)__shfl((int)idw, g * 4 + (eg >> 1)); return (eg & 1) ? (w >> 16) : (w & 0xffffu); };
-    auto load_u = [&](unsigned e, u32x4 (&uu)[4]) { const unsigned char* ur = U8 + (size_t)e * (D / 2) + seg * 16;
-#pragma unroll
-        for (int i = 0; i < 4; ++i) uu[i] = *(const u32x4*)(ur + i * 128); };
-    auto dot_u = [&](int g, unsigned e, const u32x4 (&uu)[4]) {
-        float s0 = 0.f, s1 = 0.f;
-#pragma unroll
-        for (int i = 0; i < 4; ++i) {
-            const unsigned w[4] = {uu[i].x, uu[i].y, uu[i].z, uu[i].w};
-#pragma unroll
-            for (int k = 0; k < 4; ++k) {
-                const unsigned xw[4] = {xr[i][k].x, xr[i][k].y, xr[i][k].z, xr[i][k].w};
-                s0 = dot2bf(xw[0], __builtin_amdgcn_cvt_scalef32_pk_bf16_fp4(w[k], 1.0f, 0), s0);
-                s1 = dot2bf(xw[1], __builtin_amdgcn_cvt_scalef32_pk_bf16_fp4(w[k], 1.0f, 1), s1);
-                s0 = dot2bf(xw[2], __builtin_amdgcn_cvt_scalef32_pk_bf16_fp4(w[k], 1.0f, 2), s0);
-                s1 = dot2bf(xw[3], __builtin_amdgcn_cvt_scalef32_pk_bf16_fp4(w[k], 1.0f, 3), s1);
-            }
-        }
-        float s = (s0 + s1) * xsc;
-        s += __shfl_xor(s, 1); s += __shfl_xor(s, 2); s += __shfl_xor(s, 4);
-        const float gate_e = __shfl(gt_e, g * 4 + (eg >> 1)), gate_o = __shfl(gt_o, g * 4 + (eg >> 1));
-        const float gate = (eg & 1) ? gate_o : gate_e;
-        const float ge = 0.5f * s * (1.0f + tanhf(0.7978845608028654f * (s + 0.044715f * s * s * s)));
-        if (seg == 0) wact[g * 8 + eg] = ge * gate * (1.0f / V8_SCALE); };
-    LAS unsigned short* ids16 = (LAS unsigned short*)(scr + 128);
-    ((LAS unsigned*)(scr + 128))[lane] = idw;
+    { const u32x4* xp = (const u32x4*)(XNb + (size_t)t * D + lane * 16); const u32x4 b0 = xp[0], b1 = xp[1];
+      u32x4 w; w.x = pk4_fp8(bflo(b0.x), bfhi(b0.x), bflo(b0.y), bfhi(b0.y)); w.y = pk4_fp8(bflo(b0.z), bfhi(b0.z), bflo(b0.w), bfhi(b0.w));
+      w.z = pk4_fp8(bflo(b1.x), bfhi(b1.x), bflo(b1.y), bfhi(b1.y)); w.w = pk4_fp8(bflo(b1.z), bfhi(b1.z), bflo(b1.w), bfhi(b1.w));
+      typedef int v4i_w __attribute__((ext_vector_type(4))); *(LAS v4i_w*)(x8 + lane * 16) = __builtin_bit_cast(v4i_w, w); }
+    ids16[2 * lane] = (unsigned short)(idw & 0xffffu); ids16[2 * lane + 1] = (unsigned short)(idw >> 16);
+    gl[2 * lane] = gt2.x; gl[2 * lane + 1] = gt2.y;
+    auto load_u = [&](int G, u32x4 (&uu)[8]) { const unsigned e = ids16[G * 16 + r16]; const unsigned char* ur = U8 + (size_t)e * (D / 2) + q4 * 16;
+#pragma unroll
+        for (int sI = 0; sI < 8; ++sI) uu[sI] = *(const u32x4*)(ur + sI * 64); };
+    auto mfma_u = [&](int G, const u32x4 (&uu)[8]) {
+        typedef float f32x4_t_ __attribute__((ext_vector_type(4))); f32x4_t_ a = {0.f, 0.f, 0.f, 0.f};
+#pragma unroll
+        for (int sI = 0; sI < 8; ++sI) { const u32x4 w = uu[sI]; const v8i_t A = {(int)w.x, (int)w.y, (int)w.z, (int)w.w, 0, 0, 0, 0};
+            typedef int v4i_t __attribute__((ext_vector_type(4)));
+            const v4i_t Bl = *(const LAS v4i_t*)(x8 + sI * 128 + q4 * 16), Bh = *(const LAS v4i_t*)(x8 + sI * 128 + 64 + q4 * 16);
+            const v8i_t Bx = __builtin_shufflevector(Bl, Bh, 0, 1, 2, 3, 4, 5, 6, 7);
+            a = __builtin_amdgcn_mfma_scale_f32_16x16x128_f8f6f4(A, Bx, a, 4  , 0  , 0, 0, 0, 0); }
+        const int ci = r16 & 3;
+        const float a0 = a[0], a1 = a[1], a2 = a[2], a3 = a[3];
+        const float v = ci == 0 ? a0 : (ci == 1 ? a1 : (ci == 2 ? a2 : a3));
+        const float s = v * xsc;
+        const int ei = G * 16 + 4 * q4 + ci;
+        const float gate = gl[ei];
+        const float z2 = 1.5957691216057308f * (s + 0.044715f * s * s * s);
+        const float ge = 0.5f * s * (2.0f - 2.0f * __builtin_amdgcn_rcpf(__expf(z2) + 1.0f));
+        if (r16 < 4) wact[ei] = ge * gate * (1.0f / V8_SCALE); };
     float acc[16];
 #pragma unroll
     for (int i = 0; i < 16; ++i) acc[i] = 0.f;
@@ -573,18 +613,17 @@
             }
         } };
     {
-        u32x4 uA[4], uB[4]; u32x2 vA[8], vB[8]; unsigned eA = gid(0), eB;
-        load_u(eA, uA);
-#pragma unroll 1
-        for (int g = 0; g < 16; g += 2) {
-            eB = gid(g + 1); load_u(eB, uB);
-            load_v(g, vA);
-            dot_u(g, eA, uA);
-            if (g > 0) fma_v(g - 1, vB);
-            if (g + 2 < 16) { eA = gid(g + 2); load_u(eA, uA); }
-            load_v(g + 1, vB);
-            dot_u(g + 1, eB, uB);
-            fma_v(g, vA);
+        u32x4 uA[8]; u32x2 vA[8], vB[8];
+        load_u(0, uA);
+#pragma unroll 1
+        for (int G = 0; G < 8; ++G) {
+            load_v(2 * G, vA);
+            mfma_u(G, uA);
+            __builtin_amdgcn_sched_barrier(0);
+            if (G + 1 < 8) load_u(G + 1, uA);
+            if (G > 0) fma_v(2 * G - 1, vB);
+            load_v(2 * G + 1, vB);
+            fma_v(2 * G, vA);
         }
         fma_v(15, vB);
     }
@@ -717,7 +756,7 @@
     __syncthreads();
 }
 
-constexpr int P0_NFW = 3;
+constexpr int P0_NFW = 4;
 __device__ __forceinline__ void hy_filters_wave(int item, int cw, int lane, LAS float* scr, const float* fw1, const float* fb1, const float* fw2, const float* fb2, const float* fw3, const float* fb3,
                                                 const float* fw_out, const float* freq, unsigned short* GFf, unsigned short* GFb) {
     asm volatile("" : "+v"(lane));
@@ -789,6 +828,7 @@
     }
 }
 
+constexpr int HY_TABCNT = 8;
 constexpr int HY_ROWV = 2056;
 constexpr int HY_VZ_BYTES = 16 * HY_ROWV * 2;
 constexpr int HY_GSTRIDE = 8224;
@@ -830,7 +870,21 @@
         }
     }
 }
-__device__ __forceinline__ void hy_conv_mfma(LAS unsigned char* lds, int wave, int lane, f32x16 (&acc)[2][2]) {
+struct TabJob { const float* pu; const float* pv; const float* gain; unsigned* ub; unsigned* vb; size_t first, stride, end; int cnt; };
+typedef float f4nt_t __attribute__((ext_vector_type(4)));
+__device__ __forceinline__ void tab_issue(const TabJob& jb, int j, f4nt_t (&X)[4]) {
+    size_t pi = jb.first + (size_t)j * jb.stride; pi = pi < jb.end ? pi : jb.end - 1;
+    X[0] = __builtin_nontemporal_load((const f4nt_t*)jb.pu + 2 * pi); X[1] = __builtin_nontemporal_load((const f4nt_t*)jb.pu + 2 * pi + 1);
+    X[2] = __builtin_nontemporal_load((const f4nt_t*)jb.pv + 2 * pi); X[3] = __builtin_nontemporal_load((const f4nt_t*)jb.pv + 2 * pi + 1);
+}
+__device__ __forceinline__ void tab_convert(const TabJob& jb, int j, const f4nt_t (&X)[4], float4 g0, float4 g1) {
+    const size_t pi = jb.first + (size_t)j * jb.stride;
+    const float4 a0 = make_float4(X[0].x * g0.x, X[0].y * g0.y, X[0].z * g0.z, X[0].w * g0.w), a1 = make_float4(X[1].x * g1.x, X[1].y * g1.y, X[1].z * g1.z, X[1].w * g1.w);
+    const float4 c0 = make_float4(X[2].x, X[2].y, X[2].z, X[2].w), c1 = make_float4(X[3].x, X[3].y, X[3].z, X[3].w);
+    const unsigned uw = pk8_fp4(a0, a1, U8_SCALE), vw = pk8_fp4(c0, c1, V8_SCALE);
+    if (pi < jb.end) { jb.ub[pi] = uw; jb.vb[pi] = vw; }
+}
+__device__ __forceinline__ void hy_conv_mfma(LAS unsigned char* lds, int wave, int lane, f32x16 (&acc)[2][2], const TabJob& jb) {
     const int r = lane & 31, hh = lane >> 5, ch = wave >> 2, cg = wave & 3;
 #pragma unroll
     for (int a = 0; a < 2; ++a)
@@ -841,8 +895,14 @@
     const int a_base = HY_GC_OFF + ch * HY_GCH + (r & 3) * HY_GSTRIDE + (512 + 2 * hh - (r >> 2)) * 8;
     const int b_base = ((ch * 8 + (r & 7)) * HY_ROWV + 64 * (8 * cg + (r >> 3)) + 8 * hh) * 2;
     const int dlo = 8 * cg - 31, dhi = 8 * cg + 7;
-#pragma unroll 1
-    for (int dl = dlo; dl <= dhi; ++dl) {
+    float4 g0 = make_float4(0.f, 0.f, 0.f, 0.f), g1 = g0;
+    if (jb.cnt > 0) { const float4* gq = (const float4*)(jb.gain + (size_t)((jb.first * 8) & (D - 1))); g0 = gq[0]; g1 = gq[1]; }
+    f4nt_t XA[4];
+#pragma unroll
+    for (int i = 0; i < 4; ++i) XA[i] = (f4nt_t){0.f, 0.f, 0.f, 0.f};
+    auto body = [&](int dl, int it, f4nt_t (&X)[4]) {
+        if ((it & 3) == 3 && (it >> 2) < jb.cnt) tab_convert(jb, it >> 2, X, g0, g1);
+        if ((it & 3) == 0 && (it >> 2) < jb.cnt) tab_issue(jb, it >> 2, X);
         const int sh = -128 * dl;
         bf16x8 A[2][4];
 #pragma unroll
@@ -868,7 +928,10 @@
                 }
             }
         }
-    }
+    };
+#pragma unroll 1
+    for (int dl = dlo, it = 0; dl <= dhi; ++dl, ++it) body(dl, it, XA);
+    static_assert(4 * HY_TABCNT <= 39, "the 39-iteration convolution loop must cover its table items");
 }
 __device__ __forceinline__ void hy_epilogue(LAS unsigned char* lds, int wave, int lane, const f32x16 (&acc)[2][2], const unsigned short* HYT, int gate_row, float w0, float w1, float w2, float bias, float skip) {
     const int r = lane & 31, hh = lane >> 5, ch = wave >> 2, cg = wave & 3, b = r & 7;
@@ -891,8 +954,9 @@
             }
 }
 __device__ __forceinline__ void hy_unit(int cp, LAS unsigned char* lds, const unsigned short* HYT, const unsigned short* GFf, const unsigned short* GFb,
-                                        const float* conv_w, const float* conv_b, const float* skip, unsigned short* MIXb) {
+                                        const float* conv_w, const float* conv_b, const float* skip, unsigned short* MIXb, TabJob jb) {
     const int tid = ltid(), lane = tid & 63, wave = __builtin_amdgcn_readfirstlane(tid >> 6);
+    jb.first += (size_t)tid;
     const int c0 = 2 * cp;
     if (tid < 16) ((LAS unsigned*)(lds + HY_ZP_OFF))[tid] = 0u;
     const v4u tp00 = hy_load_taps(GFf, GFb, 0, c0), tp01 = hy_load_taps(GFf, GFb, 0, c0 + 1), tp10 = hy_load_taps(GFf, GFb, 1, c0), tp11 = hy_load_taps(GFf, GFb, 1, c0 + 1);
@@ -910,7 +974,7 @@
     hy_fill_filter(lds, tp00, tp01);
     __syncthreads();
     f32x16 acc[2][2];
-    hy_conv_mfma(lds, wave, lane, acc);
+    hy_conv_mfma(lds, wave, lane, acc, jb);
     __syncthreads();
     {
         const int c = c0 + (wave >> 2), gc = 512 + c;
@@ -918,7 +982,7 @@
     }
     hy_fill_filter(lds, tp10, tp11);
     __syncthreads();
-    hy_conv_mfma(lds, wave, lane, acc);
+    { TabJob j2 = jb; j2.first += (size_t)jb.cnt * jb.stride; hy_conv_mfma(lds, wave, lane, acc, j2); }
     __syncthreads();
     {
         const int c = c0 + (wave >> 2), gc = 1024 + c;
@@ -941,7 +1005,7 @@
 constexpr int AT_KT_BYTES = 8192, AT_VT_BYTES = 8192, AT_BUF_BYTES = AT_KT_BYTES + AT_VT_BYTES;
 typedef short s16x4_t __attribute__((ext_vector_type(4)));
 constexpr int AT_TAB_OFF = 6 * AT_BUF_BYTES;
-constexpr int AT_ST_OFF = 40960;
+constexpr int AT_ST_OFF = 65536;
 struct AtTile { const unsigned short* K; const unsigned short* V; int pitch; int row0, rstride, rmin, rmax; };
 
 template <class Pol>
@@ -959,7 +1023,7 @@
 #pragma unroll
         for (int i = 0; i < 16; ++i) O[dt][i] = 0.f;
     float Ls = 0.f;
-    if constexpr (Pol::PRE) pol.pre(O, Qf, lds, r, hh);
+    if constexpr (Pol::PRE && !Pol::RESIDENT) pol.pre(O, Qf, lds, r, hh);
     const int nt = pol.ntiles();
     u32x4 kA, vA, kB, vB;
     auto g_load = [&](int j, u32x4& kreg, u32x4& vreg) { const AtTile t = pol.tile(j); int row = t.row0 + skey * t.rstride; row = row < t.rmin ? t.rmin : (row > t.rmax ? t.rmax : row);
@@ -998,7 +1062,7 @@
 #pragma unroll
                 for (int kh = 0; kh < 2; ++kh)
 #pragma unroll
-                    for (int s = 0; s < 2; ++s) {
+                    for (int s = 0; s < 2; ++s) { if (!pol.pv_live(kh, s)) continue;
                         const int key_lo = kh * 32 + 16 * s + 4 * hh + tq, cch = (4 * dt + 2 * tblk + (tp >> 1)) ^ (((tq >> 1) & 1) << 2);
                         const LAS unsigned char* ap = vt + key_lo * 128 + cch * 16 + (tp & 1) * 8;
                         const s16x4_t lo = __builtin_amdgcn_ds_read_tr16_b64_v4i16((LAS s16x4_t*)ap), hi = __builtin_amdgcn_ds_read_tr16_b64_v4i16((LAS s16x4_t*)(ap + 8 * 128));
@@ -1011,6 +1075,7 @@
         u32x4 kr[NT], vr[NT];
 #pragma unroll
         for (int j = 0; j < NT; ++j) g_load(j < nt ? j : nt - 1, kr[j], vr[j]);
+        if constexpr (Pol::PRE) pol.pre(O, Qf, lds, r, hh);
 #pragma unroll 1
         for (int b0 = 0; b0 < nt; b0 += NT) {
             __syncthreads();
@@ -1100,7 +1165,8 @@
     __device__ __forceinline__ int ntiles() const { return 4; }
     __device__ __forceinline__ AtTile tile(int j) const { return AtTile{RET + 512 + h * 64, RET + 1024 + h * 64, 2048, b * S + q0 + 64 * j, 1, 0, T - 1}; }
     __device__ __forceinline__ bool active(int) const { return true; }
-    static constexpr bool KSCALE = false, PRE = true, RESIDENT = false;
+    static constexpr bool KSCALE = false, PRE = true, RESIDENT = true; static constexpr int NT = 4;
+    __device__ __forceinline__ bool pv_live(int, int) const { return true; }
     __device__ __forceinline__ float kscale(int, int) const { return 1.0f; }
     __device__ __forceinline__ void scores(f32x16 (&Sx)[2], int j, int hh, float&) const {
         const int qk = qpos - q0 - 64 * j;
@@ -1166,32 +1232,48 @@
 
 struct NaPol {
     static constexpr bool KSCALE = false, PRE = false, RESIDENT = true; static constexpr int NT = 6;
+    const unsigned short* PJ; unsigned short* MIXb; const LAS float* btab; int b, h, g4, kr_lo, nt_, qrow, qcol, r0, wpar;
+    int offF[16], offP[4];
     __device__ __forceinline__ void scores(f32x16 (&Sx)[2], int j, int hh, float& Ls) const {
-#pragma unroll
-        for (int kh = 0; kh < 2; ++kh)
-#pragma unroll
-            for (int i = 0; i < 16; ++i) { const float sv = Sx[kh][i]; const float pvv = score(sv, kh * 32 + crow32(i, hh), j); Sx[kh][i] = pvv; Ls += pvv; }
-    }
-    const unsigned short* PJ; unsigned short* MIXb; const LAS float* btab; int b, h, g4, kr_lo, nt_, qrow, qcol, r0, c0;
+        const int ro = __builtin_amdgcn_readfirstlane(kr_lo + j - qrow + 7);
+        const LAS unsigned char* rowp = (const LAS unsigned char*)btab + ro * 128;
+        if (wpar == 0) {
+#pragma unroll
+            for (int i = 0; i < 16; ++i) { const float sv = Sx[0][i]; const float pvv = __builtin_amdgcn_exp2f(fmaf(sv, 1.4426950408889634f, *(const LAS float*)(rowp + offF[i]))); Sx[0][i] = pvv; Ls += pvv; }
+#pragma unroll
+            for (int i = 0; i < 4; ++i) { const float sv = Sx[1][i]; const float pvv = __builtin_amdgcn_exp2f(fmaf(sv, 1.4426950408889634f, *(const LAS float*)(rowp + offP[i]))); Sx[1][i] = pvv; Ls += pvv; }
+#pragma unroll
+            for (int i = 4; i < 8; ++i) Sx[1][i] = 0.f;
+        } else {
+#pragma unroll
+            for (int i = 0; i < 16; ++i) { const float sv = Sx[1][i]; const float pvv = __builtin_amdgcn_exp2f(fmaf(sv, 1.4426950408889634f, *(const LAS float*)(rowp + offF[i]))); Sx[1][i] = pvv; Ls += pvv; }
+#pragma unroll
+            for (int i = 0; i < 4; ++i) { const float sv = Sx[0][12 + i]; const float pvv = __builtin_amdgcn_exp2f(fmaf(sv, 1.4426950408889634f, *(const LAS float*)(rowp + offP[i]))); Sx[0][12 + i] = pvv; Ls += pvv; }
+#pragma unroll
+            for (int i = 8; i < 12; ++i) Sx[0][i] = 0.f;
+        }
+    }
+    __device__ __forceinline__ bool pv_live(int kh, int s) const { return wpar == 0 ? !(kh == 1 && s == 1) : !(kh == 0 && s == 0); }
     __device__ __forceinline__ void init(int unit, const unsigned short* PJ_, unsigned short* MIXb_, const LAS float* btab_) {
         PJ = PJ_; MIXb = MIXb_; btab = btab_; b = unit >> 6; h = (unit >> 3) & 7; g4 = unit & 7;
-        const int w = ltid() >> 6;
+        const int w = ltid() >> 6, hh_ = (ltid() >> 5) & 1;
+        wpar = __builtin_amdgcn_readfirstlane(w & 1);
         qrow = 4 * g4 + (w >> 1); qcol = (w & 1) * 32 + (ltid() & 31);
         r0 = qrow - 4; r0 = r0 < 0 ? 0 : (r0 > 24 ? 24 : r0);
-        c0 = qcol - 8; c0 = c0 < 0 ? 0 : (c0 > 48 ? 48 : c0);
+        int c0 = qcol - 8; c0 = c0 < 0 ? 0 : (c0 > 48 ? 48 : c0);
         int lo = 4 * g4 - 4; lo = lo < 0 ? 0 : (lo > 24 ? 24 : lo);
         int hi = 4 * g4 + 3 - 4; hi = hi < 0 ? 0 : (hi > 24 ? 24 : hi);
         kr_lo = lo; nt_ = hi + 7 - lo + 1;
+        const int kF = wpar ? 32 : 0, kP = wpar ? 0 : 32, iP = wpar ? 12 : 0;
+#pragma unroll
+        for (int i = 0; i < 16; ++i) { const int kk = kF + crow32(i, hh_); int ci = kk - qcol + 15; ci = ci < 0 ? 0 : (ci > 30 ? 30 : ci); offF[i] = ((kk >= c0 && kk < c0 + 16) ? ci : 31) * 4; }
+#pragma unroll
+        for (int i = 0; i < 4; ++i) { const int kk = kP + crow32(iP + i, hh_); int ci = kk - qcol + 15; ci = ci < 0 ? 0 : (ci > 30 ? 30 : ci); offP[i] = ((kk >= c0 && kk < c0 + 16) ? ci : 31) * 4; }
     }
     __device__ __forceinline__ const unsigned short* qptr(int) const { return PJ + (size_t)(b * S + qrow * 64 + qcol) * ODD_IN + h * 64; }
     __device__ __forceinline__ int ntiles() const { return nt_; }
     __device__ __forceinline__ AtTile tile(int j) const { return AtTile{PJ + 512 + h * 64, PJ + 1024 + h * 64, ODD_IN, b * S + (kr_lo + j) * 64, 1, 0, T - 1}; }
     __device__ __forceinline__ bool active(int j) const { const int kr = kr_lo + j; const int rr = __builtin_amdgcn_readfirstlane(r0); return kr >= rr && kr <= rr + 7; }
-    __device__ __forceinline__ float score(float s, int kk, int j) const {
-        const int kr = kr_lo + j; const bool valid = (kk >= c0) && (kk < c0 + 16);
-        int ci = kk - qcol + 15; ci = ci < 0 ? 0 : (ci > 30 ? 30 : ci);
-        const float bias = btab[(kr - qrow + 7) * 31 + ci];
-        return valid ? __builtin_amdgcn_exp2f((s + bias) * 1.4426950408889634f) : 0.f; }
     __device__ __forceinline__ void finish(const f32x16 (&O)[2], float L, int, int hh) const {
         const float il = 1.0f / L; const size_t t = (size_t)b * S + qrow * 64 + qcol;
 #pragma unroll
@@ -1205,6 +1287,7 @@
 template <int DIL>
 struct DilPolB {
     static constexpr bool KSCALE = false, PRE = false, RESIDENT = true; static constexpr int NT = (DIL == 16 ? 4 : 6);
+    __device__ __forceinline__ bool pv_live(int, int) const { return true; }
     __device__ __forceinline__ void scores(f32x16 (&Sx)[2], int j, int hh, float& Ls) const {
 #pragma unroll
         for (int kh = 0; kh < 2; ++kh)
@@ -1336,6 +1419,7 @@
         if (nloc == 0u) { xcd_barrier_complete(bar, b.x, nloc, nx); b.st[0] = nloc; b.st[1] = nx; }
         const unsigned old = xb_add(&bar[XB_XSUB(b.x)], 1u);
         const unsigned gen = old / nloc;
+        asm volatile("buffer_inv sc1" ::: "memory");
         if (old + 1u == (gen + 1u) * nloc) {
             __builtin_amdgcn_fence(__ATOMIC_RELEASE, "agent");
             asm volatile("s_waitcnt vmcnt(0)" ::: "memory");
@@ -1343,12 +1427,10 @@
             const unsigned tg = og / nx;
             if (og + 1u == (tg + 1u) * nx) xb_add(&bar[XB_TOPGEN], 1u);
             else XB_SPIN(xb_ld(&bar[XB_TOPGEN]) == tg, bar);
-            __builtin_amdgcn_fence(__ATOMIC_ACQUIRE, "agent");
             xb_add(&bar[XB_XGEN(b.x)], 1u);
             asm volatile("s_waitcnt vmcnt(0)" ::: "memory");
         } else {
             XB_SPIN(xb_ld(&bar[XB_XGEN(b.x)]) == gen, bar);
-            __builtin_amdgcn_fence(__ATOMIC_ACQUIRE, "agent");
             asm volatile("s_waitcnt vmcnt(0)" ::: "memory");
         }
     }
@@ -1451,7 +1533,7 @@
             }
             const size_t gt = (size_t)gw7 * 64 + lane, GT = (size_t)NGW7 * 64;
 #pragma unroll 8
-            for (size_t pidx = gt; pidx < (size_t)2 * 16384 * D / 8; pidx += GT) {
+            for (size_t pidx = gt; pidx < (size_t)16384 * D / 8; pidx += GT) {
                 typedef float f4nt __attribute__((ext_vector_type(4)));
                 const f4nt a0v = __builtin_nontemporal_load((const f4nt*)peer_u + 2 * pidx), a1v = __builtin_nontemporal_load((const f4nt*)peer_u + 2 * pidx + 1);
                 float4 a0 = make_float4(a0v.x, a0v.y, a0v.z, a0v.w), a1 = make_float4(a1v.x, a1v.y, a1v.z, a1v.w);
@@ -1469,15 +1551,35 @@
         pg8::Gemm g{WT_in0, Ab, HY_IN, T, D}; pg8::StaticOrder So; So.init(HY_IN, T, (int)gridDim.x, (int)blockIdx.x); pg8::EpiBf16<0> E{HYT, T, nullptr, 0, 0, 1.f};
         pg8::gemm_phase<pg8::EpiBf16<0>, pg8::StaticOrder, true, true>((PG8_LAS unsigned char*)lds, g, So, E);
     }
+    if (gridDim.x == 256) {
+        pg8::Gemm g{Ab, WT_in0 + (size_t)HY_IN * D, T, 2048, D}; const RetOrder So{(int)blockIdx.x}; pg8::EpiHead<0> E{RET, 2048, nullptr, nullptr, (const float*)CS, S - 1, EPS, 1.0f};
+        pg8::gemm_phase<pg8::EpiHead<0>, RetOrder, true, true>((PG8_LAS unsigned char*)lds, g, So, E);
+        if (blockIdx.x >= 128) {
+            asm volatile("s_waitcnt vmcnt(0)" ::: "memory");
+            __syncthreads();
+            const int k = ((int)blockIdx.x & 127) >> 3, pm = ((int)blockIdx.x & 7) * 8 + (k >> 1), b = pm >> 3, c = pm & 7, h0 = 4 * (k & 1);
+#pragma unroll 1
+            for (int hi = 0; hi < 4; ++hi) ret_kv_unit(b * 64 + (h0 + hi) * 8 + c, RET, ret_log_decay, Z, (LAS unsigned char*)lds);
+        }
+        xcd_barrier(bar);
+    } else {
+        {
+            pg8::Gemm g{Ab, WT_in0 + (size_t)HY_IN * D, T, 2048, D}; pg8::StaticOrder So; So.init(T, 2048, (int)gridDim.x, (int)blockIdx.x); pg8::EpiHead<0> E{RET, 2048, nullptr, nullptr, (const float*)CS, S - 1, EPS, 1.0f};
+            pg8::gemm_phase<pg8::EpiHead<0>, pg8::StaticOrder, true, true>((PG8_LAS unsigned char*)lds, g, So, E);
+        }
+        xcd_barrier(bar);
+        for (int u = blockIdx.x; u < NB * 8 * 8; u += gridDim.x) ret_kv_unit(UMAP(u), RET, ret_log_decay, Z, (LAS unsigned char*)lds);
+        xcd_barrier(bar);
+    }
+    for (int u = blockIdx.x; u < HYC / 2; u += gridDim.x) { const int cp = (gridDim.x == 256) ? ((u & 7) * 32 + (u >> 3)) : u;
+        TabJob jb{peer_u, peer_v, ffn_gain + D, (unsigned*)UB, (unsigned*)VB, (size_t)16384 * D / 8 + (size_t)blockIdx.x * 512, (size_t)gridDim.x * 512, (size_t)2 * 16384 * D / 8, (u == (int)blockIdx.x) ? HY_TABCNT : 0};
+        hy_unit(cp, (LAS unsigned char*)lds, HYT, GFf, GFb, hy_conv_w, hy_conv_b, hy_skip, Ab, jb); }
     {
-        pg8::Gemm g{Ab, WT_in0 + (size_t)HY_IN * D, T, 2048, D}; pg8::StaticOrder So; So.init(T, 2048, (int)gridDim.x, (int)blockIdx.x); pg8::EpiHead<0> E{RET, 2048, nullptr, nullptr, (const float*)CS, S - 1, EPS, 1.0f};
-        pg8::gemm_phase<pg8::EpiHead<0>, pg8::StaticOrder, true, true>((PG8_LAS unsigned char*)lds, g, So, E);
-    }
-    xcd_barrier(bar);
-    for (int u = blockIdx.x; u < NB * 8 * 8; u += gridDim.x) ret_kv_unit(UMAP(u), RET, ret_log_decay, Z, (LAS unsigned char*)lds);
-    xcd_barrier(bar);
-    for (int u = blockIdx.x; u < HYC / 2; u += gridDim.x) { const int cp = (gridDim.x == 256) ? ((u & 7) * 32 + (u >> 3)) : u;
-        hy_unit(cp, (LAS unsigned char*)lds, HYT, GFf, GFb, hy_conv_w, hy_conv_b, hy_skip, Ab); }
+        const int jdone = ((int)blockIdx.x < HYC / 2) ? 2 * HY_TABCNT : 0;
+        TabJob jb{peer_u, peer_v, ffn_gain + D, (unsigned*)UB, (unsigned*)VB, (size_t)16384 * D / 8 + (size_t)blockIdx.x * 512 + ltid(), (size_t)gridDim.x * 512, (size_t)2 * 16384 * D / 8, 0};
+        const float4* gq = (const float4*)(jb.gain + (size_t)((jb.first * 8) & (D - 1))); const float4 g0 = gq[0], g1 = gq[1];
+        for (int j = jdone; jb.first + (size_t)j * jb.stride < jb.end; ++j) { f4nt_t X[4]; tab_issue(jb, j, X); tab_convert(jb, j, X, g0, g1); }
+    }
     for (int u = blockIdx.x; u < NB * 8 * 8; u += gridDim.x) { RetPol P; P.init(UMAP(u), RET, ret_log_decay, ret_gn_gain, Ab, Z); attn_unit(P, (LAS unsigned char*)lds); }
     xcd_barrier(bar);
     { pg8::Gemm g{Ab, WT_out0, T, D, D}; pg8::StaticOrder So; So.init(T, D, (int)gridDim.x, (int)blockIdx.x); pg8::EpiResXB<false> E{x, D, XB, RSS0, 1.0f};
@@ -1494,7 +1596,7 @@
         LAS float* tab = (LAS float*)((LAS unsigned char*)lds + AT_TAB_OFF);
         const int um = UMAP(u);
         __syncthreads();
-        if (ltid() < 15 * 31) tab[ltid()] = na_rpb[((um >> 3) & 7) * (15 * 31) + ltid()];
+        if (ltid() < 15 * 32) { const int tr_ = ltid() >> 5, tc_ = ltid() & 31; tab[ltid()] = tc_ < 31 ? na_rpb[((um >> 3) & 7) * (15 * 31) + tr_ * 31 + tc_] * 1.4426950408889634f : -__builtin_inff(); }
         NaPol P; P.init(um, PROJ, Ab, tab); attn_unit(P, (LAS unsigned char*)lds);
     }
     {
```

After: 1.249 ms. 7.6% less time.
